# Kernel optimization log

Hardware: AMD Instinct MI355X
Metric: run time of the kernel (lower is better)

The kernel has to match this reference:

```python
"""Hybrid decoder trunk: DEPTH layers of a Griffin-style gated parallel mixer block
(multi-scale causal pooling branch + HGRN2 gated linear recurrence branch),
followed by cross-attention into a fixed memory and a SwiGLU FFN.

Inputs:
  x   : (BATCH, SEQ, D_MODEL) float32 residual stream
  mem : (BATCH, MEM_LEN, D_MODEL) float32 memory tokens
  plus per-layer parameters stacked along a leading DEPTH axis.
Output:
  (BATCH, SEQ, D_MODEL) final-RMSNorm'd residual stream.
"""
import jax, jax.numpy as jnp
from jax import lax
import numpy as np

D_MODEL = 2048
BATCH = 4
SEQ = 2048
DEPTH = 4

MEM_LEN = 256
EPS = 1e-6
POOL_DIM = D_MODEL // 2
POOL_WINDOWS = (2, 4, 8, 16)
POOL_GROUPS = len(POOL_WINDOWS)
POOL_GROUP_DIM = POOL_DIM // POOL_GROUPS
HGRN_DIM = D_MODEL // 2
HGRN_EXPAND = 128
HGRN_HEADS = HGRN_DIM // HGRN_EXPAND
HGRN_KEY_DIM = HGRN_EXPAND
HGRN_VAL_DIM = HGRN_DIM // HGRN_HEADS
FORGET_DIM = HGRN_HEADS * HGRN_KEY_DIM
CHUNK = 64
X_HEADS = 4
X_HEAD_DIM = D_MODEL // X_HEADS
D_FF = -(-(8 * D_MODEL) // (3 * 256)) * 256
IN_COLS = POOL_DIM + 2 * FORGET_DIM + 2 * HGRN_DIM + 2 * D_MODEL
IN_SPLITS = (
    POOL_DIM,
    POOL_DIM + FORGET_DIM,
    POOL_DIM + 2 * FORGET_DIM,
    POOL_DIM + 2 * FORGET_DIM + HGRN_DIM,
    POOL_DIM + 2 * FORGET_DIM + 2 * HGRN_DIM,
    POOL_DIM + 2 * FORGET_DIM + 2 * HGRN_DIM + D_MODEL,
)


def rmsnorm(x, gain):
    x32 = x.astype(jnp.float32)
    y = x32 * lax.rsqrt(jnp.mean(x32 * x32, axis=-1, keepdims=True) + EPS)
    return (y * gain.astype(jnp.float32)).astype(x.dtype)


def causal_multiscale_pool(a, w_group, scale):
    """a: (B,S,POOL_DIM). Group g: trailing mean over POOL_WINDOWS[g] positions
    (count excludes positions before the sequence start) minus the token itself,
    then per-group linear map (G,Dg,Dg) and per-channel scale (POOL_DIM,)."""
    B_, S_, _ = a.shape
    a32 = a.astype(jnp.float32)
    csum = jnp.pad(jnp.cumsum(a32, axis=1), ((0, 0), (1, 0), (0, 0)))
    t = np.arange(S_)
    outs = []
    for g, w in enumerate(POOL_WINDOWS):
        lo, hi = g * POOL_GROUP_DIM, (g + 1) * POOL_GROUP_DIM
        c = csum[..., lo:hi]
        start = np.maximum(t + 1 - w, 0)
        count = jnp.asarray(np.minimum(t + 1, w).astype(np.float32))[None, :, None]
        window_mean = (c[:, 1:] - c[:, start]) / count
        outs.append(window_mean - a32[..., lo:hi])
    pooled = jnp.stack(outs, axis=2).astype(a.dtype)
    mixed = jnp.einsum('bsgc,gcd->bsgd', pooled, w_group)
    return mixed.reshape(B_, S_, POOL_DIM) * scale


def hgrn2_chunked(q, k, v, log_f):
    """Chunkwise gated linear recurrence with per-key-channel decay.
    q,k,log_f: (B,S,H,K); v: (B,S,H,V), float32.
    S_t = diag(f_t) S_{t-1} + k_t v_t^T ; o_t = S_t^T q_t."""
    B_, S_, H, K = q.shape
    V = v.shape[-1]
    nc = S_ // CHUNK

    def to_chunks(z):
        return z.reshape(B_, nc, CHUNK, H, z.shape[-1]).transpose(1, 0, 3, 2, 4)

    qc, kc, vc, gc = to_chunks(q), to_chunks(k), to_chunks(v), to_chunks(log_f)
    causal = jnp.tril(jnp.ones((CHUNK, CHUNK), dtype=bool))

    def step(state, inp):
        q_, k_, v_, g_ = inp
        b = jnp.cumsum(g_, axis=2)
        rel = b[:, :, :, None, :] - b[:, :, None, :, :]
        decay = jnp.exp(jnp.where(causal[:, :, None], rel, -jnp.inf))
        scores = jnp.einsum('bhtsk,bhsk->bhts', decay * q_[:, :, :, None, :], k_)
        o_intra = jnp.einsum('bhts,bhsv->bhtv', scores, v_)
        o_inter = jnp.einsum('bhtk,bhkv->bhtv', q_ * jnp.exp(b), state)
        b_last = b[:, :, -1:, :]
        k_dec = k_ * jnp.exp(b_last - b)
        new_state = state * jnp.exp(b_last[:, :, 0, :])[..., None] \
            + jnp.einsum('bhsk,bhsv->bhkv', k_dec, v_)
        return new_state, o_intra + o_inter

    state0 = jnp.zeros((B_, H, K, V), jnp.float32)
    _, o = lax.scan(step, state0, (qc, kc, vc, gc))
    return o.transpose(1, 0, 3, 2, 4).reshape(B_, S_, H, V)


def hgrn2_branch(z_q, z_f, z_i, z_og, lb, norm_gain):
    """HGRN2 token mixer on its column slice. lb: (FORGET_DIM,) lower bound in [0,1)."""
    B_, S_, _ = z_q.shape
    dt = z_i.dtype
    zf = z_f.astype(jnp.float32)
    lb = lb.astype(jnp.float32)
    q = jax.nn.silu(z_q.astype(jnp.float32))
    log_f = jnp.logaddexp(jnp.log(lb), jnp.log1p(-lb) + jax.nn.log_sigmoid(zf))
    k = (1.0 - lb) * jax.nn.sigmoid(-zf)
    shp_k = (B_, S_, HGRN_HEADS, HGRN_KEY_DIM)
    o = hgrn2_chunked(q.reshape(shp_k), k.reshape(shp_k),
                      z_i.astype(jnp.float32).reshape(B_, S_, HGRN_HEADS, HGRN_VAL_DIM),
                      log_f.reshape(shp_k))
    o = o * lax.rsqrt(jnp.mean(o * o, axis=-1, keepdims=True) + EPS)
    o = o.reshape(B_, S_, HGRN_DIM) * norm_gain.astype(jnp.float32)
    return (o * jax.nn.silu(z_og.astype(jnp.float32))).astype(dt)


def memory_cross_attention(h, mem_n, w_q, w_kv, w_o):
    B_, S_, _ = h.shape
    M_ = mem_n.shape[1]
    q = (h @ w_q).reshape(B_, S_, X_HEADS, X_HEAD_DIM)
    k, v = jnp.split(mem_n @ w_kv, 2, axis=-1)
    k = k.reshape(B_, M_, X_HEADS, X_HEAD_DIM)
    v = v.reshape(B_, M_, X_HEADS, X_HEAD_DIM)
    s = jnp.einsum('bshd,bmhd->bhsm', q, k).astype(jnp.float32) * (X_HEAD_DIM ** -0.5)
    p = jax.nn.softmax(s, axis=-1).astype(h.dtype)
    o = jnp.einsum('bhsm,bmhd->bshd', p, v).reshape(B_, S_, D_MODEL)
    return o @ w_o


def swiglu(h, w_in, w_out):
    g, u = jnp.split(h @ w_in, 2, axis=-1)
    return (jax.nn.silu(g) * u) @ w_out


def setup_inputs(seed: int = 0) -> dict:
    key = jax.random.key(seed)
    ks = jax.random.split(key, 24)
    f32 = jnp.float32

    def nrm(k, shape, fan_in):
        return jax.random.normal(k, shape, f32) * (fan_in ** -0.5)

    def gain(k, shape):
        return 1.0 + 0.02 * jax.random.normal(k, shape, f32)

    return {
        "x": jax.random.normal(ks[0], (BATCH, SEQ, D_MODEL), f32),
        "mem": jax.random.normal(ks[1], (BATCH, MEM_LEN, D_MODEL), f32),
        "w_in": nrm(ks[2], (DEPTH, D_MODEL, IN_COLS), D_MODEL),
        "w_pool_group": nrm(ks[3], (DEPTH, POOL_GROUPS, POOL_GROUP_DIM, POOL_GROUP_DIM), POOL_GROUP_DIM),
        "pool_scale": gain(ks[4], (DEPTH, POOL_DIM)),
        "hgrn_lower_bounds": 0.1 * jax.random.normal(ks[5], (DEPTH, FORGET_DIM), f32),
        "hgrn_norm": gain(ks[6], (DEPTH, HGRN_DIM)),
        "w_branch_pool": nrm(ks[7], (DEPTH, POOL_DIM, D_MODEL), POOL_DIM),
        "w_branch_hgrn": nrm(ks[8], (DEPTH, HGRN_DIM, D_MODEL), HGRN_DIM),
        "w_mix_out": nrm(ks[9], (DEPTH, D_MODEL, D_MODEL), D_MODEL),
        "norm_mix": gain(ks[10], (DEPTH, D_MODEL)),
        "norm_mem": gain(ks[11], (DEPTH, D_MODEL)),
        "norm_cross": gain(ks[12], (DEPTH, D_MODEL)),
        "w_xq": nrm(ks[13], (DEPTH, D_MODEL, D_MODEL), D_MODEL),
        "w_xkv": nrm(ks[14], (DEPTH, D_MODEL, 2 * D_MODEL), D_MODEL),
        "w_xo": nrm(ks[15], (DEPTH, D_MODEL, D_MODEL), D_MODEL),
        "norm_ffn": gain(ks[16], (DEPTH, D_MODEL)),
        "w_ffn_in": nrm(ks[17], (DEPTH, D_MODEL, 2 * D_FF), D_MODEL),
        "w_ffn_out": nrm(ks[18], (DEPTH, D_FF, D_MODEL), D_FF),
        "norm_final": gain(ks[19], (D_MODEL,)),
    }


def reference(x, mem, w_in, w_pool_group, pool_scale, hgrn_lower_bounds, hgrn_norm,
              w_branch_pool, w_branch_hgrn, w_mix_out, norm_mix, norm_mem, norm_cross,
              w_xq, w_xkv, w_xo, norm_ffn, w_ffn_in, w_ffn_out, norm_final):
    lb_all = jnp.cumsum(jax.nn.softmax(hgrn_lower_bounds.astype(jnp.float32), axis=0), axis=0)
    lb_all = lb_all - lb_all[0:1]
    h = x
    for l in range(DEPTH):
        u = rmsnorm(h, norm_mix[l])
        z = u @ w_in[l]
        z_pool, z_q, z_f, z_i, z_og, z_ga, z_gb = jnp.split(z, IN_SPLITS, axis=-1)
        a_out = causal_multiscale_pool(z_pool, w_pool_group[l], pool_scale[l])
        b_out = hgrn2_branch(z_q, z_f, z_i, z_og, lb_all[l], hgrn_norm[l])
        merged = jax.nn.sigmoid(z_ga) * (a_out @ w_branch_pool[l]) \
            + jax.nn.sigmoid(z_gb) * (b_out @ w_branch_hgrn[l])
        h = h + merged @ w_mix_out[l]
        mem_n = rmsnorm(mem, norm_mem[l])
        h = h + memory_cross_attention(rmsnorm(h, norm_cross[l]), mem_n,
                                       w_xq[l], w_xkv[l], w_xo[l])
        h = h + swiglu(rmsnorm(h, norm_ffn[l]), w_ffn_in[l], w_ffn_out[l])
    return rmsnorm(h, norm_final)
```

## Files before the change

### kernel.hip

```cpp
#include <hip/hip_runtime.h>
#include <cstdio>
#include <cstdint>

#ifndef MK_PER_PHASE
#define MK_PER_PHASE 0
#endif

#define LAS __attribute__((address_space(3)))
#define GAS __attribute__((address_space(1)))
typedef unsigned short bf16_t;
typedef short bf16x8 __attribute__((ext_vector_type(8)));
typedef float f32x4 __attribute__((ext_vector_type(4)));
typedef unsigned u32x4 __attribute__((ext_vector_type(4)));
typedef unsigned u32x2 __attribute__((ext_vector_type(2)));

constexpr int DM = 2048, NB = 4, SEQ = 2048, DEPTH = 4, MEML = 256;
constexpr int MROWS = NB * SEQ;
constexpr int MEMROWS = NB * MEML;
constexpr int PD = 1024, HDIM = 1024, XH = 4, XHD = 512, DFF = 5632, INC = 9216;
constexpr float EPS = 1e-6f;
constexpr float LOG2E = 1.4426950408889634f;

typedef __bf16 bf16x2_t __attribute__((ext_vector_type(2)));
typedef float f32x2_t __attribute__((ext_vector_type(2)));
__device__ __forceinline__ unsigned cvt_pk_bf16(float lo, float hi) { const f32x2_t v = {lo, hi}; const bf16x2_t r = __builtin_convertvector(v, bf16x2_t); return __builtin_bit_cast(unsigned, r); }
__device__ __forceinline__ float bf_lo(unsigned w) { return __uint_as_float(w << 16); }
__device__ __forceinline__ float bf_hi(unsigned w) { return __uint_as_float(w & 0xffff0000u); }
__device__ __forceinline__ float bf2f(bf16_t h) { return __uint_as_float(((unsigned)h) << 16); }
__device__ __forceinline__ bf16_t f2bf(float f) { return (bf16_t)(cvt_pk_bf16(f, 0.f) & 0xffffu); }
__device__ __forceinline__ float ex2(float x) { return __builtin_amdgcn_exp2f(x); }
__device__ __forceinline__ float rcpf_(float x) { return __builtin_amdgcn_rcpf(x); }
__device__ __forceinline__ float sigm(float z) { return rcpf_(1.0f + ex2(-z * LOG2E)); }
__device__ __forceinline__ void st_bf16x8(bf16_t* p, const f32x4 a, const f32x4 b) {
    u32x4 w; w.x = cvt_pk_bf16(a[0], a[1]); w.y = cvt_pk_bf16(a[2], a[3]); w.z = cvt_pk_bf16(b[0], b[1]); w.w = cvt_pk_bf16(b[2], b[3]);
    *(u32x4*)p = w;
}
__device__ __forceinline__ void ld_bf16x8(const bf16_t* p, f32x4& a, f32x4& b) {
    const u32x4 w = *(const u32x4*)p;
    a = (f32x4){bf_lo(w.x), bf_hi(w.x), bf_lo(w.y), bf_hi(w.y)}; b = (f32x4){bf_lo(w.z), bf_hi(w.z), bf_lo(w.w), bf_hi(w.w)};
}

namespace pg8 {
constexpr int BM = 256, BK = 64, HALF = 128, HTB = HALF * BK * 2, STAGE_BYTES = 8 * HTB, NXCD = 8, WGM = 8;
__host__ __device__ __forceinline__ int lds_byte(int r, int c) { const int st = (r >> 4) * 2 + (c >> 5), rr = r & 15, cc = c & 31, ob = rr * 64 + cc * 2; return st * 1024 + (ob ^ (((ob >> 9) & 1) << 5)); }
__host__ __device__ __forceinline__ void stage_rc(int b, int& R, int& C) { const int st = b / 1024, sb = b % 1024, swz = sb ^ (((sb >> 9) & 1) << 5); R = (st >> 1) * 16 + swz / 64; C = (st & 1) * 32 + (swz % 64) / 2; }
__host__ __device__ __forceinline__ int perm32(int rho) { const int n = rho >> 4, i = rho & 15; return 8 * (i >> 2) + 4 * n + (i & 3); }

struct Unit { int pm, pn; long aoff, boff; };
struct Gemm { const bf16_t* A; const bf16_t* Bt; int lda, ldb, K; };

struct Sched {
    int nM, nN, nwg, G, c, a_sh, b_sh, mode, i0, i1; long a_pm, a_pn, b_pm, b_pn;
    __device__ __forceinline__ void init(int nM_, int nN_, int G_, int c_, long apm, long apn, int ash, long bpm, int bsh, long bpn) {
        nM = nM_; nN = nN_; nwg = nM * nN; G = G_; c = c_; mode = 0; i0 = 0; i1 = 1 << 20; a_pm = apm; a_pn = apn; a_sh = ash; b_pm = bpm; b_sh = bsh; b_pn = bpn; }
    __device__ __forceinline__ void init_plain(int nM_, int nN_, int G_, int c_, int lda, int ldb) { init(nM_, nN_, G_, c_, (long)BM * lda * 2, 0, 0, 0, 0, (long)BM * ldb * 2); }
    __device__ __forceinline__ bool next(int i, Unit& u) const {
        if (i + i0 >= i1) return false;
        const long L = (long)(i + i0) * G + c; if (L >= nwg) return false;
        int wgid = (int)L; { const int q = nwg / NXCD, r = nwg % NXCD, xcd = wgid % NXCD, off = wgid / NXCD; wgid = (xcd < r ? xcd * (q + 1) : r * (q + 1) + (xcd - r) * q) + off; }
        const int nig = WGM * nN, gid = wgid / nig, fm = gid * WGM, gsz = (nM - fm) < WGM ? (nM - fm) : WGM;
        u.pm = fm + ((wgid % nig) % gsz); u.pn = (wgid % nig) / gsz;
        u.aoff = (long)u.pm * a_pm + (long)(u.pn >> a_sh) * a_pn; u.boff = (long)(u.pm >> b_sh) * b_pm + (long)u.pn * b_pn;
        if (mode == 1) {
            u.aoff = (long)(u.pm >> 2) * (256L * 16384 * 2) + (long)(u.pm & 3) * 1024; u.boff = (long)(u.pm & 3) * 1024 + (long)u.pn * (256L * 2048 * 2); }
        else if (mode == 2) {
            u.aoff = (long)(u.pm & 7) * (256L * 2048 * 2) + (long)u.pn * 1024; u.boff = (long)(u.pm >> 3) * (256L * 16384 * 2) + (long)u.pn * 1024; }
        return true;
    }
};

template <class Epi, bool ALIGN_EPI = true>
__device__ __forceinline__ void gemm_phase(LAS unsigned char* lds, const Gemm g, const Sched& S, const Epi& E) {
    int tid = threadIdx.x; asm volatile("" : "+v"(tid));
    const int wid = __builtin_amdgcn_readfirstlane(tid >> 6), lane = tid & 63, wr = wid >> 2, wc = wid & 3, fr = lane & 15, fq = lane >> 4;
    int K = g.K; asm volatile("" : "+s"(K));
    const int nt = K / BK;
    unsigned voffA[2], voffB[2];
#pragma unroll
    for (int i = 0; i < 2; ++i) { int R, C; stage_rc(tid * 16 + i * 8192, R, C); const int Rb = (R & ~31) + perm32(R & 31);
        voffA[i] = (unsigned)(R * g.lda + C) * 2u; voffB[i] = (unsigned)(Rb * g.ldb + C) * 2u; }
    const size_t kstep = (size_t)(BK * 2);
    const size_t hstepA = (size_t)HALF * g.lda * 2, hstepB = (size_t)HALF * g.ldb * 2;
    const unsigned ldsw = (unsigned)wid * 1024u;
    const int aoff = lds_byte(wr * 64 + fr, fq * 8), boff = lds_byte(wc * 32 + fr, fq * 8);
#define PG8_SA(b, h) (((b) * 2 + (h)) * HTB)
#define PG8_SB(b, h) ((4 + (b) * 2 + (h)) * HTB)
#define PG8_STAGE(bufoff, gbase, voff) do { _Pragma("unroll") for (int _i = 0; _i < 2; ++_i) \
        __builtin_amdgcn_global_load_lds((const unsigned*)((const char*)(gbase) + (voff)[_i]), (LAS unsigned*)(lds + (bufoff) + ldsw + _i * 8192), 16, 0, 0); } while (0)
#define PG8_LDA(dst, b, h) do { _Pragma("unroll") for (int m = 0; m < 4; ++m) _Pragma("unroll") for (int k = 0; k < 2; ++k) dst[m][k] = *(const LAS bf16x8*)(lds + PG8_SA(b, h) + aoff + m * 2048 + k * 1024); } while (0)
#define PG8_LDB(dst, b, h) do { _Pragma("unroll") for (int n = 0; n < 2; ++n) _Pragma("unroll") for (int k = 0; k < 2; ++k) dst[n][k] = *(const LAS bf16x8*)(lds + PG8_SB(b, h) + boff + n * 2048 + k * 1024); } while (0)
#define PG8_MMA(ai, bj, At, Bt) do { __builtin_amdgcn_s_setprio(1); _Pragma("unroll") for (int m = 0; m < 4; ++m) _Pragma("unroll") for (int n = 0; n < 2; ++n) _Pragma("unroll") for (int k = 0; k < 2; ++k) \
        acc[ai][bj][m][n] = __builtin_amdgcn_mfma_f32_16x16x32_bf16(Bt[n][k], At[m][k], acc[ai][bj][m][n], 0, 0, 0); __builtin_amdgcn_s_setprio(0); } while (0)
#define PG8_WAIT_V(n) asm volatile("s_waitcnt vmcnt(" #n ")" ::: "memory")
#define PG8_WAIT_L(n) asm volatile("s_waitcnt lgkmcnt(" #n ")" ::: "memory")
#define PG8_BAR __builtin_amdgcn_s_barrier()
#define PG8_SCHED __builtin_amdgcn_sched_barrier(0)
    Unit cur, nxt; int ui = 0;
    if (!S.next(0, cur)) return;
    f32x4 acc[2][2][4][2];
#pragma unroll
    for (int a = 0; a < 2; ++a)
#pragma unroll
        for (int b = 0; b < 2; ++b)
#pragma unroll
            for (int m = 0; m < 4; ++m)
#pragma unroll
                for (int n = 0; n < 2; ++n) acc[a][b][m][n] = (f32x4){0.f, 0.f, 0.f, 0.f};
    bf16x8 At[4][2], B0[2][2], B1[2][2];
    const char* cA = (const char*)g.A + cur.aoff; const char* cB = (const char*)g.Bt + cur.boff;
    PG8_STAGE(PG8_SB(0, 0), cB, voffB); PG8_STAGE(PG8_SB(0, 1), cB + hstepB, voffB); PG8_STAGE(PG8_SA(0, 0), cA, voffA); PG8_STAGE(PG8_SA(0, 1), cA + hstepA, voffA);
    if (wr == 1) PG8_BAR;
    PG8_WAIT_V(2); PG8_BAR;
    PG8_STAGE(PG8_SB(1, 0), cB + kstep, voffB); PG8_STAGE(PG8_SA(1, 0), cA + kstep, voffA); PG8_STAGE(PG8_SB(1, 1), cB + hstepB + kstep, voffB);
    PG8_WAIT_V(6); PG8_BAR;
    for (;;) {
        const bool has_next = S.next(ui + 1, nxt);
        const char* nA = has_next ? (const char*)g.A + nxt.aoff : cA; const char* nB = has_next ? (const char*)g.Bt + nxt.boff : cB;
        for (int hh = 0; hh < (Epi::HAS_MID ? 2 : 1); ++hh) {
        if constexpr (Epi::HAS_MID) { if (hh == 1) { int le = lane; asm volatile("" : "+v"(le)); E.mid(acc, cur, wr, wc, le & 15, le >> 4); } }
        const int t_lo = Epi::HAS_MID ? hh * (nt >> 1) : 0, t_hi = Epi::HAS_MID ? (hh + 1) * (nt >> 1) : nt;
        for (int t = t_lo; t < t_hi; t += 2) {
            const bool last = (t == nt - 2);
            const char* a1 = cA + (size_t)(t + 1) * kstep;
            const char* a2 = last ? nA : cA + (size_t)(t + 2) * kstep; const char* b2 = last ? nB : cB + (size_t)(t + 2) * kstep;
            const char* a3 = a2 + kstep; const char* b3 = b2 + kstep;
            PG8_LDB(B0, 0, 0); PG8_LDB(B1, 0, 1); PG8_SCHED; PG8_LDA(At, 0, 0); PG8_STAGE(PG8_SA(1, 1), a1 + hstepA, voffA);
            PG8_WAIT_V(8); PG8_WAIT_L(0); PG8_BAR; PG8_MMA(0, 0, At, B0); PG8_MMA(0, 1, At, B1); PG8_BAR; PG8_SCHED;
            PG8_LDA(At, 0, 1); PG8_STAGE(PG8_SB(0, 0), b2, voffB); PG8_STAGE(PG8_SB(0, 1), b2 + hstepB, voffB); PG8_STAGE(PG8_SA(0, 0), a2, voffA);
            PG8_WAIT_V(8); PG8_WAIT_L(0); PG8_BAR; PG8_MMA(1, 0, At, B0); PG8_MMA(1, 1, At, B1); PG8_BAR; PG8_SCHED;
            PG8_LDB(B0, 1, 0); PG8_LDB(B1, 1, 1); PG8_SCHED; PG8_LDA(At, 1, 0); PG8_STAGE(PG8_SA(0, 1), a2 + hstepA, voffA);
            PG8_WAIT_V(8); PG8_WAIT_L(0); PG8_BAR; PG8_MMA(0, 0, At, B0); PG8_MMA(0, 1, At, B1); PG8_BAR; PG8_SCHED;
            PG8_LDA(At, 1, 1); PG8_STAGE(PG8_SB(1, 0), b3, voffB); PG8_STAGE(PG8_SB(1, 1), b3 + hstepB, voffB); PG8_STAGE(PG8_SA(1, 0), a3, voffA);
            PG8_WAIT_V(8); PG8_WAIT_L(0); PG8_BAR; PG8_MMA(1, 0, At, B0); PG8_MMA(1, 1, At, B1); PG8_BAR; PG8_SCHED;
        }
        }
        if constexpr (ALIGN_EPI) { if (wr == 0) PG8_BAR; }
        if constexpr (!Epi::AFTER_DRAIN) { int le = lane; asm volatile("" : "+v"(le));
            E(acc, cur, wr, wc, le & 15, le >> 4); }
        if (!has_next) break;
#pragma unroll
        for (int a = 0; a < 2; ++a)
#pragma unroll
            for (int b = 0; b < 2; ++b)
#pragma unroll
                for (int m = 0; m < 4; ++m)
#pragma unroll
                    for (int n = 0; n < 2; ++n) acc[a][b][m][n] = (f32x4){0.f, 0.f, 0.f, 0.f};
        cur = nxt; cA = nA; cB = nB; ++ui;
        if constexpr (ALIGN_EPI) { if (wr == 1) PG8_BAR; }
    }
    PG8_WAIT_V(0);
    if constexpr (!ALIGN_EPI) { if (wr == 0) PG8_BAR; }
    PG8_BAR;
    if constexpr (Epi::AFTER_DRAIN) { int le = lane; asm volatile("" : "+v"(le)); E.fused(acc, cur, wr, wc, le & 15, le >> 4, lds, wid, le); }
#undef PG8_SA
#undef PG8_SB
#undef PG8_STAGE
#undef PG8_LDA
#undef PG8_LDB
#undef PG8_MMA
#undef PG8_WAIT_V
#undef PG8_WAIT_L
#undef PG8_BAR
#undef PG8_SCHED
}

#define ROWG(base, u, ai, m, wr, ld, esz) ((char*)(base) + (size_t)((u).pm * BM + (ai) * HALF + (wr) * 64 + (m) * 16) * (size_t)(ld) * (esz))
__device__ __forceinline__ void load_rstd(const float* SS, const Unit& u, int wr, int fr, int fq, float (&rs)[2][4]) {
    const unsigned loff = (unsigned)((2 * fq) * MROWS + fr) * 4u;
#pragma unroll
    for (int ai = 0; ai < 2; ++ai)
#pragma unroll
        for (int m = 0; m < 4; ++m) { const char* sb = (const char*)(SS + (u.pm * BM + ai * HALF + wr * 64 + m * 16)); const char* sb2 = sb + (size_t)MROWS * 4;
            float s = *(const float*)(sb + loff) + *(const float*)(sb2 + loff);
            s += __shfl_xor(s, 16); s += __shfl_xor(s, 32);
            rs[ai][m] = __builtin_amdgcn_rsqf(s * (1.0f / DM) + EPS); }
}

__host__ __device__ __forceinline__ int zperm(int t) { return (t == 16 || t == 17) ? t + 4 : ((t == 20 || t == 21) ? t - 4 : t); }
struct EpiZ {
    static constexpr bool AFTER_DRAIN = false, HAS_MID = false;
    bf16_t *ZP, *Q, *KK, *V, *OG, *GA, *GB; float* G; const float* SS; const float* LB;
    __device__ __forceinline__ void operator()(const f32x4 (&acc)[2][2][4][2], const Unit& u, int wr, int wc, int fr, int fq) const {
        const int cl = wc * 32 + 8 * fq; const int pn = zperm(u.pn);
        float rs[2][4]; load_rstd(SS, u, wr, fr, fq, rs);
        if (pn >= 8 && pn < 12) {
            const int cb = (pn - 8) * 256 + cl;
            const unsigned lo4 = (unsigned)(fr * HDIM + cb) * 4u, lo2 = (unsigned)(fr * HDIM + cb) * 2u;
#pragma unroll
            for (int bj = 0; bj < 2; ++bj) {
                const f32x4 l0 = *(const f32x4*)(LB + cb + bj * HALF), l1 = *(const f32x4*)(LB + cb + bj * HALF + 4);
#pragma unroll
                for (int ai = 0; ai < 2; ++ai)
#pragma unroll
                    for (int m = 0; m < 4; ++m) { const float r = rs[ai][m];
                        f32x4 gg[2], kk[2];
#pragma unroll
                        for (int n = 0; n < 2; ++n) { const f32x4 lb = n ? l1 : l0;
#pragma unroll
                            for (int j = 0; j < 4; ++j) { float z = acc[ai][bj][m][n][j] * r; z = fminf(fmaxf(z, -80.f), 80.f);
                                const float e = ex2(-z * LOG2E), sg = rcpf_(1.0f + e), om = 1.0f - lb[j];
                                gg[n][j] = __builtin_amdgcn_logf(lb[j] + om * sg); kk[n][j] = om * e * sg; } }
                        char* gb = ROWG(G, u, ai, m, wr, HDIM, 4) + bj * HALF * 4; char* kb = ROWG(KK, u, ai, m, wr, HDIM, 2) + bj * HALF * 2;
                        *(f32x4*)(gb + lo4) = gg[0]; *(f32x4*)(gb + lo4 + 16) = gg[1];
                        st_bf16x8((bf16_t*)(kb + lo2), kk[0], kk[1]); } }
        } else {
            bf16_t* dst; int ld, cb, ty;
            if (pn < 4) { dst = ZP; ld = PD; cb = pn * 256; ty = 0; }
            else if (pn < 8) { dst = Q; ld = HDIM; cb = (pn - 4) * 256; ty = 1; }
            else if (pn < 16) { dst = V; ld = HDIM; cb = (pn - 12) * 256; ty = 0; }
            else if (pn < 20) { dst = OG; ld = HDIM; cb = (pn - 16) * 256; ty = 1; }
            else if (pn < 28) { dst = GA; ld = DM; cb = (pn - 20) * 256; ty = 2; }
            else { dst = GB; ld = DM; cb = (pn - 28) * 256; ty = 2; }
            const unsigned loff = (unsigned)(fr * ld + cb + cl) * 2u;
#define EPZ_LOOP(BODY) _Pragma("unroll") for (int ai = 0; ai < 2; ++ai) _Pragma("unroll") for (int m = 0; m < 4; ++m) { const float r = rs[ai][m]; const float rn = -r * LOG2E; (void)rn; char* rb = ROWG(dst, u, ai, m, wr, ld, 2); \
                _Pragma("unroll") for (int bj = 0; bj < 2; ++bj) { f32x4 v[2]; _Pragma("unroll") for (int n = 0; n < 2; ++n) { const f32x4 a = acc[ai][bj][m][n]; BODY } \
                    st_bf16x8((bf16_t*)(rb + loff + bj * HALF * 2), v[0], v[1]); } }
            if (ty == 0) { EPZ_LOOP( v[n] = a * r; ) }
            else if (ty == 1) { EPZ_LOOP( const f32x4 t = a * rn; f32x4 e; e[0] = ex2(t[0]); e[1] = ex2(t[1]); e[2] = ex2(t[2]); e[3] = ex2(t[3]); const f32x4 d = e + 1.0f;
                                          f32x4 sg; sg[0] = rcpf_(d[0]); sg[1] = rcpf_(d[1]); sg[2] = rcpf_(d[2]); sg[3] = rcpf_(d[3]); v[n] = (a * r) * sg; ) }
            else { EPZ_LOOP( const f32x4 t = a * rn; f32x4 e; e[0] = ex2(t[0]); e[1] = ex2(t[1]); e[2] = ex2(t[2]); e[3] = ex2(t[3]); const f32x4 d = e + 1.0f;
                             f32x4 sg; sg[0] = rcpf_(d[0]); sg[1] = rcpf_(d[1]); sg[2] = rcpf_(d[2]); sg[3] = rcpf_(d[3]); v[n] = sg; ) }
#undef EPZ_LOOP
        }
    }
};
struct EpiRowScale {
    static constexpr bool AFTER_DRAIN = false, HAS_MID = false;
    bf16_t* O; int ldc; const float* SS; const float* RS; float cst;
    __device__ __forceinline__ void operator()(const f32x4 (&acc)[2][2][4][2], const Unit& u, int wr, int wc, int fr, int fq) const {
        const unsigned loff = (unsigned)(fr * ldc + u.pn * BM + wc * 32 + 8 * fq) * 2u;
        float rs[2][4];
        if (SS) load_rstd(SS, u, wr, fr, fq, rs);
        else {
#pragma unroll
            for (int ai = 0; ai < 2; ++ai)
#pragma unroll
                for (int m = 0; m < 4; ++m) rs[ai][m] = *(const float*)((const char*)(RS + (u.pm * BM + ai * HALF + wr * 64 + m * 16)) + (unsigned)fr * 4u); }
#pragma unroll
        for (int ai = 0; ai < 2; ++ai)
#pragma unroll
            for (int m = 0; m < 4; ++m) { const float r = rs[ai][m] * cst; char* rb = ROWG(O, u, ai, m, wr, ldc, 2);
#pragma unroll
                for (int bj = 0; bj < 2; ++bj) st_bf16x8((bf16_t*)(rb + loff + bj * HALF * 2), acc[ai][bj][m][0] * r, acc[ai][bj][m][1] * r); }
    }
};
struct EpiColScale {
    static constexpr bool AFTER_DRAIN = false, HAS_MID = false;
    bf16_t* O; int ldc; const float* CS;
    __device__ __forceinline__ void operator()(const f32x4 (&acc)[2][2][4][2], const Unit& u, int wr, int wc, int fr, int fq) const {
        const int col0 = u.pn * BM + wc * 32 + 8 * fq; const unsigned loff = (unsigned)(fr * ldc + col0) * 2u;
        f32x4 cs[2][2];
#pragma unroll
        for (int bj = 0; bj < 2; ++bj)
#pragma unroll
            for (int n = 0; n < 2; ++n) cs[bj][n] = CS ? *(const f32x4*)(CS + col0 + bj * HALF + 4 * n) : (f32x4){1.f, 1.f, 1.f, 1.f};
#pragma unroll
        for (int ai = 0; ai < 2; ++ai)
#pragma unroll
            for (int m = 0; m < 4; ++m) { char* rb = ROWG(O, u, ai, m, wr, ldc, 2);
#pragma unroll
                for (int bj = 0; bj < 2; ++bj) st_bf16x8((bf16_t*)(rb + loff + bj * HALF * 2), acc[ai][bj][m][0] * cs[bj][0], acc[ai][bj][m][1] * cs[bj][1]); }
    }
};
struct EpiFfn {
    static constexpr bool AFTER_DRAIN = false, HAS_MID = false;
    bf16_t* ACT; const float* SS;
    __device__ __forceinline__ void operator()(const f32x4 (&acc)[2][2][4][2], const Unit& u, int wr, int wc, int fr, int fq) const {
        const unsigned loff = (unsigned)(fr * DFF + u.pn * HALF + wc * 32 + 8 * fq) * 2u;
        float rs[2][4]; load_rstd(SS, u, wr, fr, fq, rs);
#pragma unroll
        for (int ai = 0; ai < 2; ++ai)
#pragma unroll
            for (int m = 0; m < 4; ++m) { const float r = rs[ai][m], rn = -r * LOG2E, rr = r * r; f32x4 v[2]; char* rb = ROWG(ACT, u, ai, m, wr, DFF, 2);
#pragma unroll
                for (int n = 0; n < 2; ++n) { const f32x4 g = acc[ai][0][m][n], up = acc[ai][1][m][n]; const f32x4 t = g * rn;
                    f32x4 e; e[0] = ex2(t[0]); e[1] = ex2(t[1]); e[2] = ex2(t[2]); e[3] = ex2(t[3]); const f32x4 d = e + 1.0f;
                    f32x4 sg; sg[0] = rcpf_(d[0]); sg[1] = rcpf_(d[1]); sg[2] = rcpf_(d[2]); sg[3] = rcpf_(d[3]);
                    v[n] = ((g * up) * rr) * sg; }
                st_bf16x8((bf16_t*)(rb + loff), v[0], v[1]); }
    }
};
struct EpiBranch {
    static constexpr bool AFTER_DRAIN = false, HAS_MID = true;
    bf16_t* O; const bf16_t* GA; const bf16_t* GB;
    __device__ __forceinline__ void mid(f32x4 (&acc)[2][2][4][2], const Unit& u, int wr, int wc, int fr, int fq) const {
        const unsigned loff = (unsigned)(fr * DM + u.pn * BM + wc * 32 + 8 * fq) * 2u;
#pragma unroll
        for (int ai = 0; ai < 2; ++ai) {
            u32x4 ga[4][2], gb[4][2];
#pragma unroll
            for (int m = 0; m < 4; ++m) { const char* pa = ROWG(GA, u, ai, m, wr, DM, 2); const char* pb = ROWG(GB, u, ai, m, wr, DM, 2);
#pragma unroll
                for (int bj = 0; bj < 2; ++bj) { ga[m][bj] = *(const u32x4*)(pa + loff + bj * HALF * 2); gb[m][bj] = *(const u32x4*)(pb + loff + bj * HALF * 2); } }
#pragma unroll
            for (int m = 0; m < 4; ++m)
#pragma unroll
                for (int bj = 0; bj < 2; ++bj) { const u32x4 a = ga[m][bj], g = gb[m][bj];
                    const f32x4 a0 = {bf_lo(a.x), bf_hi(a.x), bf_lo(a.y), bf_hi(a.y)}, a1 = {bf_lo(a.z), bf_hi(a.z), bf_lo(a.w), bf_hi(a.w)};
                    const f32x4 b0 = {bf_lo(g.x), bf_hi(g.x), bf_lo(g.y), bf_hi(g.y)}, b1 = {bf_lo(g.z), bf_hi(g.z), bf_lo(g.w), bf_hi(g.w)};
#pragma unroll
                    for (int j = 0; j < 4; ++j) { acc[ai][bj][m][0][j] *= a0[j] * rcpf_(b0[j]); acc[ai][bj][m][1][j] *= a1[j] * rcpf_(b1[j]); } }
            asm volatile("" ::: "memory"); }
    }
    __device__ __forceinline__ void operator()(const f32x4 (&acc)[2][2][4][2], const Unit& u, int wr, int wc, int fr, int fq) const {
        const unsigned loff = (unsigned)(fr * DM + u.pn * BM + wc * 32 + 8 * fq) * 2u;
        u32x4 gb[2][4][2];
#pragma unroll
        for (int ai = 0; ai < 2; ++ai)
#pragma unroll
            for (int m = 0; m < 4; ++m) { const char* pb = ROWG(GB, u, ai, m, wr, DM, 2);
#pragma unroll
                for (int bj = 0; bj < 2; ++bj) gb[ai][m][bj] = *(const u32x4*)(pb + loff + bj * HALF * 2); }
#pragma unroll
        for (int ai = 0; ai < 2; ++ai)
#pragma unroll
            for (int m = 0; m < 4; ++m) { char* ob = ROWG(O, u, ai, m, wr, DM, 2);
#pragma unroll
                for (int bj = 0; bj < 2; ++bj) { const u32x4 g = gb[ai][m][bj];
                    const f32x4 b0 = {bf_lo(g.x), bf_hi(g.x), bf_lo(g.y), bf_hi(g.y)}, b1 = {bf_lo(g.z), bf_hi(g.z), bf_lo(g.w), bf_hi(g.w)};
                    st_bf16x8((bf16_t*)(ob + loff + bj * HALF * 2), acc[ai][bj][m][0] * b0, acc[ai][bj][m][1] * b1); } }
    }
};
struct EpiRes {
    static constexpr bool AFTER_DRAIN = true, HAS_MID = false;
    bf16_t* HB; float* SS;
    __device__ __forceinline__ void fused(f32x4 (&acc)[2][2][4][2], const Unit& u, int wr, int wc, int fr, int fq, LAS unsigned char* lds, int wid, int lane) const {
        LAS float* P = (LAS float*)lds;
        const unsigned lo2 = (unsigned)(fr * DM + u.pn * BM + wc * 32 + 8 * fq) * 2u;
        u32x4 hv[2][4][2];
#pragma unroll
        for (int ai = 0; ai < 2; ++ai)
#pragma unroll
            for (int m = 0; m < 4; ++m) { const char* hb2 = ROWG(HB, u, ai, m, wr, DM, 2);
#pragma unroll
                for (int bj = 0; bj < 2; ++bj) hv[ai][m][bj] = *(const u32x4*)(hb2 + lo2 + bj * HALF * 2); }
#pragma unroll
        for (int ai = 0; ai < 2; ++ai)
#pragma unroll
            for (int m = 0; m < 4; ++m) { const int rl = ai * HALF + wr * 64 + m * 16 + fr; char* hb2 = ROWG(HB, u, ai, m, wr, DM, 2); float s = 0.f;
#pragma unroll
                for (int bj = 0; bj < 2; ++bj) { const u32x4 w = hv[ai][m][bj];
                    const f32x4 h0 = (f32x4){bf_lo(w.x), bf_hi(w.x), bf_lo(w.y), bf_hi(w.y)} + acc[ai][bj][m][0], h1 = (f32x4){bf_lo(w.z), bf_hi(w.z), bf_lo(w.w), bf_hi(w.w)} + acc[ai][bj][m][1];
                    st_bf16x8((bf16_t*)(hb2 + lo2 + bj * HALF * 2), h0, h1);
                    s += (h0[0] * h0[0] + h0[1] * h0[1]) + (h0[2] * h0[2] + h0[3] * h0[3]) + (h1[0] * h1[0] + h1[1] * h1[1]) + (h1[2] * h1[2] + h1[3] * h1[3]); }
                s += __shfl_xor(s, 16); s += __shfl_xor(s, 32);
                if (fq == 0) P[rl * 4 + wc] = s; }
        asm volatile("s_waitcnt lgkmcnt(0)" ::: "memory"); __builtin_amdgcn_s_barrier(); asm volatile("" ::: "memory");
        const int tid = wid * 64 + lane;
        if (tid < 256) { const f32x4 p = *(const LAS f32x4*)(P + tid * 4); SS[(size_t)u.pn * MROWS + u.pm * BM + tid] = (p[0] + p[1]) + (p[2] + p[3]); }
        asm volatile("s_waitcnt lgkmcnt(0)" ::: "memory"); __builtin_amdgcn_s_barrier(); asm volatile("" ::: "memory");
    }
};
struct EpiSoftmax {
    static constexpr bool AFTER_DRAIN = true, HAS_MID = false;
    bf16_t* P; int ldc; const float* SS; float cst;
    __device__ __forceinline__ void fused(f32x4 (&acc)[2][2][4][2], const Unit& u, int wr, int wc, int fr, int fq, LAS unsigned char* lds, int wid, int lane) const {
        LAS float* X1 = (LAS float*)lds; LAS float* X2 = (LAS float*)(lds + 4096);
        const unsigned loff = (unsigned)(fr * ldc + u.pn * BM + wc * 32 + 8 * fq) * 2u;
        float rs[2][4]; load_rstd(SS, u, wr, fr, fq, rs);
#pragma unroll
        for (int ai = 0; ai < 2; ++ai)
#pragma unroll
            for (int m = 0; m < 4; ++m) { const int rl = ai * HALF + wr * 64 + m * 16 + fr; const float r = rs[ai][m] * cst; float mx = -3.0e38f;
#pragma unroll
                for (int bj = 0; bj < 2; ++bj)
#pragma unroll
                    for (int n = 0; n < 2; ++n)
#pragma unroll
                        for (int j = 0; j < 4; ++j) { const float v = acc[ai][bj][m][n][j] * r; acc[ai][bj][m][n][j] = v; mx = fmaxf(mx, v); }
                mx = fmaxf(mx, __shfl_xor(mx, 16)); mx = fmaxf(mx, __shfl_xor(mx, 32));
                if (fq == 0) X1[rl * 4 + wc] = mx; }
        asm volatile("s_waitcnt lgkmcnt(0)" ::: "memory"); __builtin_amdgcn_s_barrier(); asm volatile("" ::: "memory");
#pragma unroll
        for (int ai = 0; ai < 2; ++ai)
#pragma unroll
            for (int m = 0; m < 4; ++m) { const int rl = ai * HALF + wr * 64 + m * 16 + fr; const f32x4 q = *(const LAS f32x4*)(X1 + rl * 4);
                const float mx = fmaxf(fmaxf(q[0], q[1]), fmaxf(q[2], q[3])) * LOG2E; float s = 0.f;
#pragma unroll
                for (int bj = 0; bj < 2; ++bj)
#pragma unroll
                    for (int n = 0; n < 2; ++n)
#pragma unroll
                        for (int j = 0; j < 4; ++j) { const float e = ex2(acc[ai][bj][m][n][j] * LOG2E - mx); acc[ai][bj][m][n][j] = e; s += e; }
                s += __shfl_xor(s, 16); s += __shfl_xor(s, 32);
                if (fq == 0) X2[rl * 4 + wc] = s; }
        asm volatile("s_waitcnt lgkmcnt(0)" ::: "memory"); __builtin_amdgcn_s_barrier(); asm volatile("" ::: "memory");
#pragma unroll
        for (int ai = 0; ai < 2; ++ai)
#pragma unroll
            for (int m = 0; m < 4; ++m) { const int rl = ai * HALF + wr * 64 + m * 16 + fr; const f32x4 q = *(const LAS f32x4*)(X2 + rl * 4);
                const float inv = 1.0f / ((q[0] + q[1]) + (q[2] + q[3])); char* rb = ROWG(P, u, ai, m, wr, ldc, 2);
#pragma unroll
                for (int bj = 0; bj < 2; ++bj) st_bf16x8((bf16_t*)(rb + loff + bj * HALF * 2), acc[ai][bj][m][0] * inv, acc[ai][bj][m][1] * inv); }
        asm volatile("s_waitcnt lgkmcnt(0)" ::: "memory"); __builtin_amdgcn_s_barrier(); asm volatile("" ::: "memory");
    }
};
}

constexpr size_t MiB = 1u << 20;
constexpr size_t WS_CTL = 0, CTL_ZERO_BYTES = 1 * MiB;
constexpr size_t WS_LB = 1 * MiB;
constexpr size_t WS_RSM = 1 * MiB + 64 * 1024;
constexpr size_t WS_SS = 1 * MiB + 128 * 1024;
constexpr size_t WS_SSQ = 2 * MiB;
constexpr size_t WS_WL = 4 * MiB;
constexpr size_t WL_WIN = 0, WL_WG = 36 * MiB, WL_WBR = 37 * MiB, WL_WMIX = 45 * MiB, WL_WXQ = 53 * MiB, WL_WXO = 61 * MiB, WL_WFI = 69 * MiB, WL_WFO = 113 * MiB, WL_SIZE = 135 * MiB;
constexpr size_t WS_WK = WS_WL + 4 * WL_SIZE;
constexpr size_t WS_WV = WS_WK + 32 * MiB;
constexpr size_t WS_HB = WS_WV + 32 * MiB;
constexpr size_t WS_ZP = WS_HB + 32 * MiB;
constexpr size_t WS_Q = WS_ZP + 16 * MiB;
constexpr size_t WS_KK = WS_Q + 16 * MiB;
constexpr size_t WS_V = WS_KK + 16 * MiB;
constexpr size_t WS_G = WS_V + 16 * MiB;
constexpr size_t WS_OG = WS_G + 32 * MiB;
constexpr size_t WS_GA = WS_OG + 16 * MiB;
constexpr size_t WS_GB = WS_GA + 32 * MiB;
constexpr size_t WS_POOLED = WS_GB + 32 * MiB;
constexpr size_t WS_AB = WS_POOLED + 16 * MiB;
constexpr size_t WS_ORAW = WS_AB + 32 * MiB;
constexpr size_t WS_MERGED = WS_ORAW + 16 * MiB;
constexpr size_t WS_P = WS_MERGED + 32 * MiB;
constexpr size_t WS_ACT = WS_P + 16 * MiB;
constexpr size_t WS_KVB = WS_ACT + 88 * MiB;
constexpr size_t WS_MQ = WS_KVB + 32 * MiB;
constexpr size_t WS_VW = WS_MQ + 64 * MiB;
constexpr size_t WS_MEMB = WS_VW + 64 * MiB;
constexpr size_t WS_HIMG = WS_MEMB + 4 * MiB;
constexpr size_t WS_HVEC = WS_HIMG + 52 * MiB;
constexpr size_t WS_END = WS_HVEC + 1 * MiB;
constexpr int CW_BAR = 4096;

constexpr int RING_BYTES = 131072, LDS_BYTES = 163840, LDSCTL_OFF = LDS_BYTES - 1024, MISC_OFF = LDSCTL_OFF + 320;
constexpr int NWAVES = 8;

#define XB_TMO      128
#define XB_XCNT(j)  (256  + 64 * (j))
#define XB_XSUB(j)  (1280 + 64 * (j))
#define XB_XGEN(j)  (2304 + 64 * (j))
#define XB_TOP      3328
#define XB_TOPGEN   3392
#define XCD_BAR_WORDS 3456
#define XB_SPIN_CAP (1u << 18)
__device__ __forceinline__ unsigned xb_ld(unsigned* p)              { return __hip_atomic_load(p, __ATOMIC_RELAXED, __HIP_MEMORY_SCOPE_AGENT); }
__device__ __forceinline__ unsigned xb_add(unsigned* p, unsigned v) { return __hip_atomic_fetch_add(p, v, __ATOMIC_RELAXED, __HIP_MEMORY_SCOPE_AGENT); }
__device__ __forceinline__ unsigned xb_xcc_id() { return (unsigned)__builtin_amdgcn_s_getreg((3 << 11) | 20) & 0xFu; }
#define XB_SPIN(cond, bar) do { unsigned _sp = 0; while (cond) { __builtin_amdgcn_s_sleep(1); \
    if ((++_sp & 255u) == 0u) { if (xb_ld(&(bar)[XB_TMO])) break; if (_sp > XB_SPIN_CAP) { atomicAdd(&(bar)[XB_TMO], 1u); break; } } } } while (0)
struct XcdBarrier { unsigned* bar; unsigned x; volatile LAS unsigned* st; };
__device__ __forceinline__ XcdBarrier xcd_barrier_post(unsigned* bar, volatile LAS unsigned* st) {
    XcdBarrier b; b.bar = bar; b.x = xb_xcc_id(); b.st = st;
    if (threadIdx.x == 0) (void)xb_add(&bar[XB_XCNT(b.x)], 1u);
    return b;
}
__device__ __forceinline__ void xcd_barrier_complete(unsigned* bar, unsigned x, unsigned& nloc, unsigned& nx) {
    const unsigned G = gridDim.x * gridDim.y * gridDim.z;
    unsigned sum, cnt, mine, sp = 0u;
    for (;;) {
        sum = 0u; cnt = 0u; mine = 0u;
#pragma unroll
        for (unsigned j = 0; j < 16; ++j) { const unsigned c = xb_ld(&bar[XB_XCNT(j)]); sum += c; cnt += (c > 0u) ? 1u : 0u; mine = (j == x) ? c : mine; }
        if (sum == G) break;
        __builtin_amdgcn_s_sleep(1);
        if ((++sp & 255u) == 0u) { if (xb_ld(&bar[XB_TMO])) break; if (sp > XB_SPIN_CAP) { atomicAdd(&bar[XB_TMO], 1u); break; } }
    }
    nloc = mine > 0u ? mine : 1u; nx = cnt > 0u ? cnt : 1u;
}
__device__ __forceinline__ void xcd_barrier(const XcdBarrier& b) {
    asm volatile("s_waitcnt vmcnt(0)" ::: "memory");
    __syncthreads();
    if (threadIdx.x == 0) {
        unsigned* bar = b.bar;
        __builtin_amdgcn_s_waitcnt(0);
        unsigned nloc = b.st[0], nx = b.st[1];
        if (nloc == 0u) { xcd_barrier_complete(bar, b.x, nloc, nx); b.st[0] = nloc; b.st[1] = nx; }
        const unsigned old = xb_add(&bar[XB_XSUB(b.x)], 1u);
        const unsigned gen = old / nloc;
        if (old + 1u == (gen + 1u) * nloc) {
            __builtin_amdgcn_fence(__ATOMIC_RELEASE, "agent");
            asm volatile("s_waitcnt vmcnt(0)" ::: "memory");
            const unsigned og = xb_add(&bar[XB_TOP], 1u);
            const unsigned tg = og / nx;
            if (og + 1u == (tg + 1u) * nx) xb_add(&bar[XB_TOPGEN], 1u);
            else XB_SPIN(xb_ld(&bar[XB_TOPGEN]) == tg, bar);
            __builtin_amdgcn_fence(__ATOMIC_ACQUIRE, "agent");
            xb_add(&bar[XB_XGEN(b.x)], 1u);
            asm volatile("s_waitcnt vmcnt(0)" ::: "memory");
        } else {
            XB_SPIN(xb_ld(&bar[XB_XGEN(b.x)]) == gen, bar);
            __builtin_amdgcn_fence(__ATOMIC_ACQUIRE, "agent");
            asm volatile("s_waitcnt vmcnt(0)" ::: "memory");
        }
    }
    __syncthreads();
}

struct Frame {
    LAS unsigned char* lds;
    int vcu, G;
    const float* const* in; float* out; unsigned char* ws;
};
#define LDS_WAIT() asm volatile("s_waitcnt lgkmcnt(0)" ::: "memory")
__device__ __forceinline__ int opaque_tid() { int t = threadIdx.x; asm volatile("" : "+v"(t)); return t; }
__device__ __forceinline__ unsigned char* opq(unsigned char* p) { asm volatile("" : "+s"(p)); return p; }
#define PHASE_IDS() const int tid = opaque_tid(), lane = tid & 63, wave = __builtin_amdgcn_readfirstlane(tid >> 6); (void)lane; (void)wave
__device__ __forceinline__ float wave_sum(float v) {
#pragma unroll
    for (int o = 1; o < 64; o <<= 1) v += __shfl_xor(v, o);
    return v;
}

constexpr int IT_WIN = 32 * 144, IT_WG = 64, IT_BR = 16 * 32, IT_SQ = 32 * 32, IT_FI = 32 * 176, IT_FO = 88 * 32;
constexpr int IT_LAYER = IT_WIN + IT_WG + 2 * IT_BR + 5 * IT_SQ + IT_FI + IT_FO;
constexpr int CV_N1 = 8096, CV_N3 = 1024, CV_N2 = 8096, CV_SLOT = CV_N1 + CV_N3 + CV_N2;
constexpr int CV_L0_LATE_LO = 2 * IT_SQ + IT_WIN + IT_WG + 2 * IT_BR + IT_SQ, CV_L0_LATE_HI = CV_L0_LATE_LO + IT_FI + IT_FO;
static_assert(CV_SLOT <= IT_LAYER - 2 * IT_SQ, "the K/V weight items (last in a layer) always belong to the prologue");
struct CvtJob { const float* W; const float* gain; bf16_t* WT; int src_ld, dst_ld, k0, n0, dst_col, plain; long dst_row; };
__device__ __forceinline__ void cvt_decode(const float* const* in, unsigned char* ws, int l, int r, CvtJob& j) {
    unsigned char* wl = ws + WS_WL + (size_t)l * WL_SIZE;
    j.gain = nullptr; j.dst_col = 0; j.src_ld = DM; j.dst_ld = DM; j.plain = 0;
    if (r < IT_SQ) { const int kb = r / 32, nb = r % 32; j.W = in[13] + (size_t)l * DM * DM; j.gain = in[12] + l * DM; j.WT = (bf16_t*)(wl + WL_WXQ); j.k0 = 64 * kb; j.n0 = 64 * nb; j.dst_row = 0; j.plain = 1; return; } r -= IT_SQ;
    if (r < IT_SQ) { const int kb = r / 32, nb = r % 32; j.W = in[15] + (size_t)l * DM * DM; j.WT = (bf16_t*)(wl + WL_WXO); j.k0 = 64 * kb; j.n0 = 64 * nb; j.dst_row = 64 * nb; return; } r -= IT_SQ;
    if (r < IT_WIN) { const int kb = r / 144, nb = r % 144; j.W = in[2] + (size_t)l * DM * INC; j.src_ld = INC; j.gain = in[10] + l * DM; j.WT = (bf16_t*)(wl + WL_WIN); j.k0 = 64 * kb; j.n0 = 64 * nb; j.dst_row = 256 * pg8::zperm(nb >> 2) + 64 * (nb & 3); return; } r -= IT_WIN;
    if (r < IT_WG) { const int g = r / 16, rr = r % 16, kb = rr / 4, nb = rr % 4; j.W = in[3] + (size_t)(l * 4 + g) * 256 * 256; j.src_ld = 256; j.WT = (bf16_t*)(wl + WL_WG); j.dst_ld = 256; j.k0 = 64 * kb; j.n0 = 64 * nb; j.dst_row = g * 256 + 64 * nb; return; } r -= IT_WG;
    if (r < IT_BR) { const int kb = r / 32, nb = r % 32; j.W = in[7] + (size_t)l * PD * DM; j.WT = (bf16_t*)(wl + WL_WBR); j.k0 = 64 * kb; j.n0 = 64 * nb; j.dst_row = 64 * nb; return; } r -= IT_BR;
    if (r < IT_BR) { const int kb = r / 32, nb = r % 32; j.W = in[8] + (size_t)l * HDIM * DM; j.WT = (bf16_t*)(wl + WL_WBR); j.k0 = 64 * kb; j.n0 = 64 * nb; j.dst_row = 64 * nb; j.dst_col = PD; return; } r -= IT_BR;
    if (r < IT_SQ) { const int kb = r / 32, nb = r % 32; j.W = in[9] + (size_t)l * DM * DM; j.WT = (bf16_t*)(wl + WL_WMIX); j.k0 = 64 * kb; j.n0 = 64 * nb; j.dst_row = 64 * nb; return; } r -= IT_SQ;
    if (r < IT_FI) { const int kb = r / 176, nb = r % 176, n0 = 64 * nb, s = n0 / DFF, jj = n0 % DFF; j.W = in[17] + (size_t)l * DM * 2 * DFF; j.src_ld = 2 * DFF; j.gain = in[16] + l * DM; j.WT = (bf16_t*)(wl + WL_WFI);
        j.k0 = 64 * kb; j.n0 = n0; j.dst_row = 256 * (jj / 128) + 128 * s + (jj % 128); return; } r -= IT_FI;
    if (r < IT_FO) { const int kb = r / 32, nb = r % 32; j.W = in[18] + (size_t)l * DFF * DM; j.WT = (bf16_t*)(wl + WL_WFO); j.dst_ld = DFF; j.k0 = 64 * kb; j.n0 = 64 * nb; j.dst_row = 64 * nb; return; } r -= IT_FO;
    if (r < IT_SQ) { const int kb = r / 32, nb = r % 32; j.W = in[14] + (size_t)l * DM * 2 * DM; j.src_ld = 2 * DM; j.gain = in[11] + l * DM; j.WT = (bf16_t*)(ws + WS_WK); j.k0 = 64 * kb; j.n0 = 64 * nb; j.dst_row = (long)l * DM + 64 * nb; return; } r -= IT_SQ;
    { const int kb = r / 32, nb = r % 32; j.W = in[14] + (size_t)l * DM * 2 * DM + DM; j.src_ld = 2 * DM; j.gain = in[11] + l * DM; j.WT = (bf16_t*)(ws + WS_WV); j.k0 = 64 * kb; j.n0 = 64 * nb; j.dst_row = (long)l * DM + 64 * nb; }
}
__device__ __forceinline__ void cvt_load(const CvtJob& j, f32x4 (&v)[16], int lane) {
    const int kr = lane >> 4, n4 = lane & 15;
#pragma unroll
    for (int i = 0; i < 16; ++i) v[i] = __builtin_nontemporal_load((const f32x4*)(j.W + (size_t)(j.k0 + 4 * i + kr) * j.src_ld + j.n0 + 4 * n4));
}
__device__ __forceinline__ void cvt_store(const CvtJob& j, const f32x4 (&v)[16], LAS float* scr, int lane) {
    const int kr = lane >> 4, n4 = lane & 15, c = lane & 3;
    if (j.plain) {
#pragma unroll
        for (int i = 0; i < 16; ++i) { const int k = j.k0 + 4 * i + kr; const float g = j.gain ? j.gain[k] : 1.0f; const f32x4 x = v[i] * g;
            u32x2 w; w.x = cvt_pk_bf16(x[0], x[1]); w.y = cvt_pk_bf16(x[2], x[3]);
            __builtin_nontemporal_store(w, (u32x2*)(j.WT + (size_t)k * j.dst_ld + j.dst_col + j.n0 + 4 * n4)); }
        return;
    }
#pragma unroll
    for (int h = 0; h < 2; ++h) {
#pragma unroll
        for (int i = 0; i < 8; ++i) { LAS float* s = scr + (4 * i + kr) * 65 + 4 * n4; const f32x4 x = v[8 * h + i]; s[0] = x[0]; s[1] = x[1]; s[2] = x[2]; s[3] = x[3]; }
        f32x4 g0 = {1.f, 1.f, 1.f, 1.f}, g1 = g0;
        if (j.gain) { g0 = *(const f32x4*)(j.gain + j.k0 + 32 * h + 8 * c); g1 = *(const f32x4*)(j.gain + j.k0 + 32 * h + 8 * c + 4); }
        LDS_WAIT(); asm volatile("" ::: "memory");
#pragma unroll
        for (int it = 0; it < 4; ++it) { const int n = 16 * it + (lane >> 2); const LAS float* s = scr + (8 * c) * 65 + n;
            u32x4 o; o.x = cvt_pk_bf16(s[0 * 65] * g0[0], s[1 * 65] * g0[1]); o.y = cvt_pk_bf16(s[2 * 65] * g0[2], s[3 * 65] * g0[3]);
            o.z = cvt_pk_bf16(s[4 * 65] * g1[0], s[5 * 65] * g1[1]); o.w = cvt_pk_bf16(s[6 * 65] * g1[2], s[7 * 65] * g1[3]);
            __builtin_nontemporal_store(o, (u32x4*)(j.WT + (size_t)(j.dst_row + n) * j.dst_ld + j.dst_col + j.k0 + 32 * h + 8 * c)); }
        LDS_WAIT(); asm volatile("" ::: "memory");
    }
}
__device__ __forceinline__ void p_cvt_slot(Frame& F, int l, int first, int count, int part, int nparts) {
    PHASE_IDS();
    LAS float* scr = (LAS float*)(F.lds + wave * 16384);
    unsigned char* ws = opq(F.ws);
    const int step = nparts * NWAVES;
    CvtJob ja, jb; f32x4 va[16], vb[16];
    int r = part * NWAVES + wave;
    if (r < count) { cvt_decode(F.in, ws, l, first + r, ja); cvt_load(ja, va, lane); }
    while (r < count) {
        const int r2 = r + step;
        if (r2 < count) { cvt_decode(F.in, ws, l, first + r2, jb); cvt_load(jb, vb, lane); }
        cvt_store(ja, va, scr, lane);
        if (r2 >= count) break;
        const int r3 = r2 + step;
        if (r3 < count) { cvt_decode(F.in, ws, l, first + r3, ja); cvt_load(ja, va, lane); }
        cvt_store(jb, vb, scr, lane);
        r = r3;
    }
}
__device__ __forceinline__ void cvt_one(const float* const* in, unsigned char* ws, int l, int r, LAS float* scr, int lane) {
    CvtJob j; f32x4 v[16]; cvt_decode(in, ws, l, r, j); cvt_load(j, v, lane); cvt_store(j, v, scr, lane);
}
__device__ __forceinline__ void p_prologue(Frame& F) {
    PHASE_IDS();
    LAS float* scr = (LAS float*)(F.lds + wave * 16384);
    const int gw = F.vcu * NWAVES + wave, NGW = F.G * NWAVES;
    unsigned char* ws = F.ws;
    for (int c = blockIdx.x * 512 + tid; c < HDIM; c += F.G * 512) {
        const float* hl = F.in[5]; float v[4], mx = -3.0e38f;
#pragma unroll
        for (int l = 0; l < 4; ++l) { v[l] = hl[l * HDIM + c]; mx = fmaxf(mx, v[l]); }
        float s = 0.f;
#pragma unroll
        for (int l = 0; l < 4; ++l) { v[l] = expf(v[l] - mx); s += v[l]; }
        const float inv = 1.0f / s; float* LB = (float*)(ws + WS_LB); float cs = 0.f;
        LB[c] = 0.f;
#pragma unroll
        for (int l = 1; l < 4; ++l) { cs += v[l] * inv; LB[l * HDIM + c] = cs; }
    }
    {
        const float* x = F.in[0]; bf16_t* HB = (bf16_t*)(ws + WS_HB); float* SS = (float*)(ws + WS_SS);
        for (int m = gw; m < MROWS; m += NGW) {
            const f32x4* xr = (const f32x4*)(x + (size_t)m * DM) + lane; u32x2* br = (u32x2*)(HB + (size_t)m * DM) + lane;
#pragma unroll
            for (int j = 0; j < 8; ++j) { const f32x4 v = xr[64 * j]; u32x2 w; w.x = cvt_pk_bf16(v[0], v[1]); w.y = cvt_pk_bf16(v[2], v[3]); br[64 * j] = w;
                const float s = wave_sum((v[0] * v[0] + v[1] * v[1]) + (v[2] * v[2] + v[3] * v[3])); if (lane == 0) SS[(size_t)j * MROWS + m] = s; }
        }
        const float* mem = F.in[1]; bf16_t* MB = (bf16_t*)(ws + WS_MEMB); float* RSM = (float*)(ws + WS_RSM);
        for (int m = gw; m < MEMROWS; m += NGW) {
            const f32x4* xr = (const f32x4*)(mem + (size_t)m * DM) + lane; u32x2* br = (u32x2*)(MB + (size_t)m * DM) + lane; float s = 0.f;
#pragma unroll
            for (int j = 0; j < 8; ++j) { const f32x4 v = xr[64 * j]; u32x2 w; w.x = cvt_pk_bf16(v[0], v[1]); w.y = cvt_pk_bf16(v[2], v[3]); br[64 * j] = w; s += (v[0] * v[0] + v[1] * v[1]) + (v[2] * v[2] + v[3] * v[3]); }
            s = wave_sum(s); if (lane == 0) RSM[m] = __builtin_amdgcn_rsqf(s * (1.0f / DM) + EPS);
        }
    }
    {
        constexpr int REST = IT_LAYER - CV_SLOT, NIT = IT_LAYER + (DEPTH - 1) * REST;
        for (int it = gw; it < NIT; it += NGW) {
            int l = 0, r = it;
            if (it >= IT_LAYER) { const int j = it - IT_LAYER; l = 1 + j / REST; r = CV_SLOT + j % REST; }
            if (l == 0 && r >= CV_L0_LATE_LO && r < CV_L0_LATE_HI) continue;
            cvt_one(F.in, ws, l, r, scr, lane);
        }
    }
}

__device__ __forceinline__ void p_pool(Frame& F) {
    PHASE_IDS();
    const bf16_t* ZP = (const bf16_t*)(opq(F.ws) + WS_ZP); bf16_t* PO = (bf16_t*)(opq(F.ws) + WS_POOLED);
    for (int id = F.vcu * 512 + tid; id < (MROWS / 8) * 128; id += F.G * 512) {
        const int cg = id & 127, run = id >> 7, r0 = run * 8, t0 = r0 & (SEQ - 1), w = 2 << (cg >> 5);
        f32x4 s0 = {0.f, 0.f, 0.f, 0.f}, s1 = {0.f, 0.f, 0.f, 0.f};
        for (int j = 1; j < w; ++j) if (t0 - j >= 0) { f32x4 a, b; ld_bf16x8(ZP + (size_t)(r0 - j) * PD + 8 * cg, a, b); s0 += a; s1 += b; }
#pragma unroll
        for (int i = 0; i < 8; ++i) { const int t = t0 + i; f32x4 a, b; ld_bf16x8(ZP + (size_t)(r0 + i) * PD + 8 * cg, a, b); s0 += a; s1 += b;
            const float inv = 1.0f / (float)((t + 1) < w ? (t + 1) : w);
            st_bf16x8(PO + (size_t)(r0 + i) * PD + 8 * cg, s0 * inv - a, s1 * inv - b);
            if (t - w + 1 >= 0) { f32x4 c, d; ld_bf16x8(ZP + (size_t)(r0 + i - w + 1) * PD + 8 * cg, c, d); s0 -= c; s1 -= d; } }
    }
}

typedef float hg_f32x2 __attribute__((ext_vector_type(2)));
template <int CTRL> __device__ __forceinline__ float dpp_t(float v) { return __builtin_bit_cast(float, __builtin_amdgcn_mov_dpp(__builtin_bit_cast(int, v), CTRL, 0xf, 0xf, true)); }
#define dpp_f(v, ctrl) dpp_t<ctrl>(v)
constexpr int HG_IMG_BYTES = 53248, HG_IQP = 0, HG_IKP = 17408, HG_IKD = 34816;
constexpr int HG_TOT = 0;
constexpr int HS_IMG = 0, HS_VT = 2 * HG_IMG_BYTES, HS_PS = HS_VT + 3 * 2304, HS_ST = HS_PS + 2 * 9216, HS_OI = HS_ST + 3 * 4352, HS_END = HS_OI + 2 * 4096;
static_assert(HS_END <= LDSCTL_OFF, "hgrn scan LDS map");
#define HG_BAR() do { asm volatile("s_waitcnt lgkmcnt(0)" ::: "memory"); __builtin_amdgcn_s_barrier(); asm volatile("" ::: "memory"); } while (0)
__device__ __forceinline__ void hgp_load(const float* G, const bf16_t* Q, const bf16_t* KK, int unit, int wave, int lane, hg_f32x2 (&g)[8], unsigned (&q2)[8], unsigned (&k2)[8]) {
    const int b = unit >> 8, h = (unit >> 5) & 7, c = unit & 31;
    const size_t rb = (size_t)b * SEQ + (size_t)c * 64, colb = (size_t)h * 128 + 2 * lane;
#pragma unroll
    for (int i = 0; i < 8; ++i) { const size_t o = (rb + 8 * wave + i) * HDIM + colb; g[i] = *(const hg_f32x2*)(G + o); q2[i] = *(const unsigned*)(Q + o); k2[i] = *(const unsigned*)(KK + o); }
}
__device__ __forceinline__ void hgp_unit(unsigned char* IMG, float* VEC, LAS unsigned char* L, int unit, int par, int wave, int lane, const hg_f32x2 (&g)[8], const unsigned (&q2)[8], const unsigned (&k2)[8]) {
    hg_f32x2 p[8]; p[0] = g[0];
#pragma unroll
    for (int i = 1; i < 8; ++i) p[i] = p[i - 1] + g[i];
    LAS unsigned char* T = L + HG_TOT + par * 4096;
    *(LAS hg_f32x2*)(T + (wave * 128 + 2 * lane) * 4) = p[7];
    HG_BAR();
    hg_f32x2 offs = {0.f, 0.f}, bmid = {0.f, 0.f}, bl = {0.f, 0.f};
#pragma unroll
    for (int s = 0; s < 8; ++s) { const hg_f32x2 ts = *(const LAS hg_f32x2*)(T + (s * 128 + 2 * lane) * 4); if (s < wave) offs += ts; if (s < 4) bmid += ts; bl += ts; }
    const float cd0 = ex2(bl.x - bmid.x), cd1 = ex2(bl.y - bmid.y);
    unsigned char* img = IMG + (size_t)unit * HG_IMG_BYTES;
    float kd0[8], kd1[8];
#pragma unroll
    for (int i = 0; i < 8; ++i) { const int t = 8 * wave + i; const hg_f32x2 x = offs + p[i] - bmid;
        const float qa = bf_lo(q2[i]), qb = bf_hi(q2[i]), ka = bf_lo(k2[i]), kb = bf_hi(k2[i]);
        const float ep0 = ex2(fminf(x.x, 126.f)), ep1 = ex2(fminf(x.y, 126.f)), ek0 = ex2(fminf(-x.x, 126.f)), ek1 = ex2(fminf(-x.y, 126.f));
        kd0[i] = ka * ek0 * cd0; kd1[i] = kb * ek1 * cd1;
        *(unsigned*)(img + HG_IQP + t * 272 + lane * 4) = cvt_pk_bf16(qa * ep0, qb * ep1);
        *(unsigned*)(img + HG_IKP + t * 272 + lane * 4) = cvt_pk_bf16(ka * ek0, kb * ek1); }
    u32x4 w0, w1;
    w0.x = cvt_pk_bf16(kd0[0], kd0[1]); w0.y = cvt_pk_bf16(kd0[2], kd0[3]); w0.z = cvt_pk_bf16(kd0[4], kd0[5]); w0.w = cvt_pk_bf16(kd0[6], kd0[7]);
    w1.x = cvt_pk_bf16(kd1[0], kd1[1]); w1.y = cvt_pk_bf16(kd1[2], kd1[3]); w1.z = cvt_pk_bf16(kd1[4], kd1[5]); w1.w = cvt_pk_bf16(kd1[6], kd1[7]);
    *(u32x4*)(img + HG_IKD + (2 * lane) * 144 + wave * 16) = w0; *(u32x4*)(img + HG_IKD + (2 * lane + 1) * 144 + wave * 16) = w1;
    if (wave == 0) { hg_f32x2 d; d.x = ex2(bl.x); d.y = ex2(bl.y); *(hg_f32x2*)(VEC + (size_t)unit * 256 + 2 * lane) = d;
                     hg_f32x2 ci; ci.x = ex2(bmid.x); ci.y = ex2(bmid.y); *(hg_f32x2*)(VEC + (size_t)unit * 256 + 128 + 2 * lane) = ci; }
}
__device__ __forceinline__ void p_hgrn_pre(Frame& F) {
    PHASE_IDS();
    const bf16_t* Q = (const bf16_t*)(opq(F.ws) + WS_Q); const bf16_t* KK = (const bf16_t*)(opq(F.ws) + WS_KK); const float* G = (const float*)(opq(F.ws) + WS_G);
    unsigned char* IMG = opq(F.ws) + WS_HIMG; float* VEC = (float*)(opq(F.ws) + WS_HVEC);
    hg_f32x2 ga[8], gb[8]; unsigned qa[8], qb[8], ka[8], kb[8];
    int u = blockIdx.x;
    if (u < 1024) hgp_load(G, Q, KK, u, wave, lane, ga, qa, ka);
    while (u < 1024) {
        const int u2 = u + F.G;
        if (u2 < 1024) hgp_load(G, Q, KK, u2, wave, lane, gb, qb, kb);
        hgp_unit(IMG, VEC, F.lds, u, 0, wave, lane, ga, qa, ka);
        if (u2 >= 1024) break;
        const int u3 = u2 + F.G;
        if (u3 < 1024) hgp_load(G, Q, KK, u3, wave, lane, ga, qa, ka);
        hgp_unit(IMG, VEC, F.lds, u2, 1, wave, lane, gb, qb, kb);
        u = u3;
    }
    HG_BAR();
}
struct HgCtx { const bf16_t* V; const unsigned char* IMG; const float* VEC; bf16_t* ORAW; float* SSQ; LAS unsigned char* L; int tid, lane, wave, lr, lq, b, h, vs, ubase; };
__device__ __forceinline__ void hgs_dma(const HgCtx& X, int c, int buf) {
    const unsigned char* src = X.IMG + (size_t)(X.ubase + c) * HG_IMG_BYTES + X.lane * 16;
#pragma nounroll
    for (int i = 0; i < 13; ++i) { const int j = X.wave + 4 * i;
        __builtin_amdgcn_global_load_lds((const unsigned*)(src + j * 1024), (LAS unsigned*)(X.L + HS_IMG + buf * HG_IMG_BYTES + j * 1024), 16, 0, 0); }
}
__device__ __forceinline__ unsigned hgs_vload(const HgCtx& X, int c) {
    const int cc = c < SEQ / 64 ? c : SEQ / 64 - 1;
    return *(const unsigned*)(X.V + ((size_t)X.b * SEQ + (size_t)cc * 64 + (X.tid >> 3)) * HDIM + X.h * 128 + X.vs * 16 + 2 * (X.tid & 7));
}
__device__ __forceinline__ f32x4 hgs_vec(const HgCtx& X, int c, int tile, int which) {
    const int cc = c < SEQ / 64 ? c : SEQ / 64 - 1;
    return *(const f32x4*)(X.VEC + (size_t)(X.ubase + cc) * 256 + which * 128 + 16 * tile + 4 * X.lq);
}
template <int K3>
__device__ __forceinline__ void hgs_step(const HgCtx& X, int c, unsigned& v2r, f32x4& dd0r, f32x4& dd1r, f32x4& ci0r, f32x4& ci1r, f32x4& st0, f32x4& st1) {
    LAS unsigned char* L = X.L; const int wave = X.wave, lr = X.lr, lq = X.lq, tid = X.tid;
    const int par = c & 1; const bool main_on = c < SEQ / 64;
    LAS unsigned char* IM = L + HS_IMG + par * HG_IMG_BYTES; LAS unsigned char* VT = L + HS_VT + K3 * 2304;
    if (wave < 4) asm volatile("s_waitcnt vmcnt(0)" ::: "memory");
    if (main_on) { const unsigned v2 = v2r; const int s = tid >> 3, vp = tid & 7; *(LAS bf16_t*)(VT + (2 * vp) * 144 + s * 2) = (bf16_t)(v2 & 0xffffu); *(LAS bf16_t*)(VT + (2 * vp + 1) * 144 + s * 2) = (bf16_t)(v2 >> 16); }
    HG_BAR();
    const unsigned v2n = hgs_vload(X, c + 3);
    if (wave < 4) {
        if (c + 1 < SEQ / 64) hgs_dma(X, c + 1, par ^ 1);
        if (main_on) {
            LAS unsigned char* PS = L + HS_PS + par * 9216;
#pragma unroll
            for (int k = 0; k < 3; ++k) {
                int tt, sx; bool on = true;
                if (wave == 0) { tt = k < 2 ? 3 : 0; sx = k < 2 ? k : 0; }
                else if (wave == 1) { tt = k < 2 ? 3 : 1; sx = k < 2 ? 2 + k : 0; }
                else if (wave == 2) { tt = k < 2 ? 2 : 1; sx = k < 2 ? k : 1; }
                else { tt = 2; sx = 2; on = (k == 0); }
                if (on) { f32x4 a = {0.f, 0.f, 0.f, 0.f};
#pragma unroll
                    for (int ks = 0; ks < 4; ++ks) { const bf16x8 A = *(const LAS bf16x8*)(IM + HG_IKP + (16 * sx + lr) * 272 + (32 * ks + 8 * lq) * 2), B = *(const LAS bf16x8*)(IM + HG_IQP + (16 * tt + lr) * 272 + (32 * ks + 8 * lq) * 2);
                        a = __builtin_amdgcn_mfma_f32_16x16x32_bf16(A, B, a, 0, 0, 0); }
                    if (sx == tt) {
#pragma unroll
                        for (int r = 0; r < 4; ++r) if (4 * lq + r > lr) a[r] = 0.f; }
                    u32x2 w; w.x = cvt_pk_bf16(a[0], a[1]); w.y = cvt_pk_bf16(a[2], a[3]);
                    *(LAS u32x2*)(PS + (16 * tt + lr) * 144 + (16 * sx + 4 * lq) * 2) = w; } }
        }
    } else {
        const int wq = wave - 4;
        f32x4 dd0n = dd0r, dd1n = dd1r, ci0n = ci0r, ci1n = ci1r;
        if (main_on) {
            { f32x4 a2 = {0.f, 0.f, 0.f, 0.f}; LAS unsigned char* ST = L + HS_ST + K3 * 4352;
#pragma unroll
              for (int ks = 0; ks < 4; ++ks) { const bf16x8 A = *(const LAS bf16x8*)(IM + HG_IQP + (16 * wq + lr) * 272 + (32 * ks + 8 * lq) * 2), B = *(const LAS bf16x8*)(ST + lr * 272 + (32 * ks + 8 * lq) * 2);
                  a2 = __builtin_amdgcn_mfma_f32_16x16x32_bf16(A, B, a2, 0, 0, 0); }
              LAS float* OI = (LAS float*)(L + HS_OI + par * 4096);
#pragma unroll
              for (int r = 0; r < 4; ++r) OI[(16 * wq + 4 * lq + r) * 16 + lr] = a2[r]; }
            { const f32x4 dd0 = dd0r, dd1 = dd1r, ci0 = ci0r, ci1 = ci1r; LAS unsigned char* STn = L + HS_ST + ((K3 + 1) % 3) * 4352;
              st0 = st0 * dd0; st1 = st1 * dd1;
#pragma unroll
              for (int ks = 0; ks < 2; ++ks) { const bf16x8 B = *(const LAS bf16x8*)(VT + lr * 144 + (32 * ks + 8 * lq) * 2);
                  const bf16x8 A0 = *(const LAS bf16x8*)(IM + HG_IKD + (16 * wq + lr) * 144 + (32 * ks + 8 * lq) * 2), A1 = *(const LAS bf16x8*)(IM + HG_IKD + (16 * (wq + 4) + lr) * 144 + (32 * ks + 8 * lq) * 2);
                  st0 = __builtin_amdgcn_mfma_f32_16x16x32_bf16(A0, B, st0, 0, 0, 0); st1 = __builtin_amdgcn_mfma_f32_16x16x32_bf16(A1, B, st1, 0, 0, 0); }
              const f32x4 s0 = st0 * ci0, s1 = st1 * ci1;
              u32x2 w; w.x = cvt_pk_bf16(s0[0], s0[1]); w.y = cvt_pk_bf16(s0[2], s0[3]); *(LAS u32x2*)(STn + lr * 272 + (16 * wq + 4 * lq) * 2) = w;
              w.x = cvt_pk_bf16(s1[0], s1[1]); w.y = cvt_pk_bf16(s1[2], s1[3]); *(LAS u32x2*)(STn + lr * 272 + (16 * (wq + 4) + 4 * lq) * 2) = w; }
            dd0n = hgs_vec(X, c + 3, wq, 0); dd1n = hgs_vec(X, c + 3, wq + 4, 0); ci0n = hgs_vec(X, c + 4, wq, 1); ci1n = hgs_vec(X, c + 4, wq + 4, 1);
        }
        if (c >= 1) {
            LAS unsigned char* PSp = L + HS_PS + (par ^ 1) * 9216; LAS unsigned char* VTp = L + HS_VT + ((K3 + 2) % 3) * 2304; const LAS float* OIp = (const LAS float*)(L + HS_OI + (par ^ 1) * 4096);
            f32x4 a1 = {0.f, 0.f, 0.f, 0.f};
#pragma unroll
            for (int ks = 0; ks < 2; ++ks) { const bf16x8 A = *(const LAS bf16x8*)(PSp + (16 * wq + lr) * 144 + (32 * ks + 8 * lq) * 2), B = *(const LAS bf16x8*)(VTp + lr * 144 + (32 * ks + 8 * lq) * 2);
                a1 = __builtin_amdgcn_mfma_f32_16x16x32_bf16(A, B, a1, 0, 0, 0); }
            const size_t rowb = (size_t)X.b * SEQ + (size_t)(c - 1) * 64;
#pragma unroll
            for (int r = 0; r < 4; ++r) { const size_t row = rowb + 16 * wq + 4 * lq + r; const float o = a1[r] + OIp[(16 * wq + 4 * lq + r) * 16 + lr];
                X.ORAW[row * HDIM + X.h * 128 + X.vs * 16 + lr] = f2bf(o); float ss = o * o;
                ss += dpp_f(ss, 0xB1); ss += dpp_f(ss, 0x4E); ss += dpp_f(ss, 0x141); ss += dpp_f(ss, 0x140);
                if (lr == 0) X.SSQ[row * 64 + X.h * 8 + X.vs] = ss; }
        }
        dd0r = dd0n; dd1r = dd1n; ci0r = ci0n; ci1r = ci1n;
    }
    v2r = v2n;
}
__device__ __forceinline__ void p_hgrn_scan(Frame& F) {
    PHASE_IDS();
    HgCtx X; X.V = (const bf16_t*)(opq(F.ws) + WS_V); X.IMG = opq(F.ws) + WS_HIMG; X.VEC = (const float*)(opq(F.ws) + WS_HVEC);
    X.ORAW = (bf16_t*)(opq(F.ws) + WS_ORAW); X.SSQ = (float*)(opq(F.ws) + WS_SSQ); X.L = F.lds; X.tid = tid; X.lane = lane; X.wave = wave; X.lr = lane & 15; X.lq = lane >> 4;
    for (int unit = F.vcu; unit < 256; unit += F.G) {
        X.vs = unit & 7; X.h = (unit >> 3) & 7; X.b = unit >> 6; X.ubase = (X.b * 8 + X.h) * 32;
        for (int i = tid; i < 4352 / 4; i += 512) ((LAS unsigned*)(X.L + HS_ST))[i] = 0u;
        for (int i = tid; i < 2 * 9216 / 4; i += 512) ((LAS unsigned*)(X.L + HS_PS))[i] = 0u;
        if (wave < 4) hgs_dma(X, 0, 0);
        f32x4 st0 = {0.f, 0.f, 0.f, 0.f}, st1 = st0;
        const int wq = wave & 3;
        unsigned va = hgs_vload(X, 0), vb = hgs_vload(X, 1), vc = hgs_vload(X, 2);
        f32x4 d0a = hgs_vec(X, 0, wq, 0), d1a = hgs_vec(X, 0, wq + 4, 0), c0a = hgs_vec(X, 1, wq, 1), c1a = hgs_vec(X, 1, wq + 4, 1);
        f32x4 d0b = hgs_vec(X, 1, wq, 0), d1b = hgs_vec(X, 1, wq + 4, 0), c0b = hgs_vec(X, 2, wq, 1), c1b = hgs_vec(X, 2, wq + 4, 1);
        f32x4 d0c = hgs_vec(X, 2, wq, 0), d1c = hgs_vec(X, 2, wq + 4, 0), c0c = hgs_vec(X, 3, wq, 1), c1c = hgs_vec(X, 3, wq + 4, 1);
        for (int c = 0; c < SEQ / 64 + 1; c += 3) {
            hgs_step<0>(X, c, va, d0a, d1a, c0a, c1a, st0, st1);
            hgs_step<1>(X, c + 1, vb, d0b, d1b, c0b, c1b, st0, st1);
            hgs_step<2>(X, c + 2, vc, d0c, d1c, c0c, c1c, st0, st1);
        }
        HG_BAR();
    }
}
#undef HG_BAR
__device__ __forceinline__ void p_hgrn_norm(Frame& F, int layer, int part, int nparts) {
    PHASE_IDS();
    const bf16_t* ORAW = (const bf16_t*)(opq(F.ws) + WS_ORAW); const bf16_t* OG = (const bf16_t*)(opq(F.ws) + WS_OG); const float* SSQ = (const float*)(opq(F.ws) + WS_SSQ);
    const float* gain = F.in[6] + layer * HDIM; bf16_t* AB = (bf16_t*)(opq(F.ws) + WS_AB);
    const int cg = tid & 127, h = cg >> 4;
    const f32x4 n0 = *(const f32x4*)(gain + 8 * cg), n1 = *(const f32x4*)(gain + 8 * cg + 4);
    for (int row0 = part * 4 + (tid >> 7); row0 < MROWS; row0 += nparts * 16) {
        f32x4 q0[4], q1[4]; u32x4 ow[4], gw[4];
#pragma unroll
        for (int u = 0; u < 4; ++u) { const int row = row0 + u * nparts * 4; if (row < MROWS) { const float* sq = SSQ + (size_t)row * 64 + h * 8;
            q0[u] = *(const f32x4*)sq; q1[u] = *(const f32x4*)(sq + 4); ow[u] = *(const u32x4*)(ORAW + (size_t)row * HDIM + 8 * cg); gw[u] = *(const u32x4*)(OG + (size_t)row * HDIM + 8 * cg); } }
#pragma unroll
        for (int u = 0; u < 4; ++u) { const int row = row0 + u * nparts * 4; if (row < MROWS) {
            const float ss = ((q0[u][0] + q0[u][1]) + (q0[u][2] + q0[u][3])) + ((q1[u][0] + q1[u][1]) + (q1[u][2] + q1[u][3]));
            const float rstd = __builtin_amdgcn_rsqf(ss * (1.0f / 128.0f) + EPS);
            const f32x4 o0 = {bf_lo(ow[u].x), bf_hi(ow[u].x), bf_lo(ow[u].y), bf_hi(ow[u].y)}, o1 = {bf_lo(ow[u].z), bf_hi(ow[u].z), bf_lo(ow[u].w), bf_hi(ow[u].w)};
            const f32x4 g0 = {bf_lo(gw[u].x), bf_hi(gw[u].x), bf_lo(gw[u].y), bf_hi(gw[u].y)}, g1 = {bf_lo(gw[u].z), bf_hi(gw[u].z), bf_lo(gw[u].w), bf_hi(gw[u].w)};
            st_bf16x8(AB + (size_t)row * DM + PD + 8 * cg, o0 * rstd * n0 * g0, o1 * rstd * n1 * g1); } }
    }
}
__device__ __forceinline__ void p_final(Frame& F) {
    PHASE_IDS();
    const bf16_t* HB = (const bf16_t*)(opq(F.ws) + WS_HB); const float* SS = (const float*)(opq(F.ws) + WS_SS); const float* nf = F.in[19];
    const int gw = F.vcu * NWAVES + wave, NGW = F.G * NWAVES;
    for (int m = gw; m < MROWS; m += NGW) {
        float s = 0.f;
#pragma unroll
        for (int j = 0; j < 8; ++j) s += SS[(size_t)j * MROWS + m];
        const float rstd = __builtin_amdgcn_rsqf(s * (1.0f / DM) + EPS);
        const u32x4* hr = (const u32x4*)(HB + (size_t)m * DM) + lane; f32x4* orow = (f32x4*)(F.out + (size_t)m * DM) + 2 * lane; const f32x4* g4 = (const f32x4*)nf + 2 * lane;
#pragma unroll
        for (int j = 0; j < 4; ++j) { const u32x4 w = hr[64 * j];
            orow[128 * j] = (f32x4){bf_lo(w.x), bf_hi(w.x), bf_lo(w.y), bf_hi(w.y)} * rstd * g4[128 * j];
            orow[128 * j + 1] = (f32x4){bf_lo(w.z), bf_hi(w.z), bf_lo(w.w), bf_hi(w.w)} * rstd * g4[128 * j + 1]; }
    }
}

constexpr int PH_PRO = 0, PH_KV = 1, PH_MQ = 2, PH_L0 = 3, PH_PER_LAYER = 10, PH_FINAL = PH_L0 + DEPTH * PH_PER_LAYER, N_PHASES = PH_FINAL + 1;
struct Args { const float* in[20]; float* out; unsigned char* ws; int lo, hi; };
__global__ void __launch_bounds__(NWAVES * 64, 2) mk_fwd(Args args) {
    extern __shared__ __attribute__((aligned(16))) unsigned char lds_raw[];
    Frame F;
    F.lds = (LAS unsigned char*)lds_raw;
    F.G = gridDim.x; { const int bx = blockIdx.x; F.vcu = (F.G % 8 == 0) ? (bx % 8) * (F.G / 8) + bx / 8 : bx; }
    F.in = args.in; F.out = args.out; F.ws = args.ws;
    unsigned char* ws = args.ws;
    for (int u = threadIdx.x; u < (LDS_BYTES - LDSCTL_OFF) / 4; u += NWAVES * 64) ((LAS unsigned*)(F.lds + LDSCTL_OFF))[u] = 0u;
    __syncthreads();
    const int lo = args.lo, hi = args.hi;
    unsigned* barw = (unsigned*)(ws + WS_CTL) + CW_BAR;
    XcdBarrier bar; bar.bar = barw; bar.x = 0; bar.st = (volatile LAS unsigned*)(F.lds + MISC_OFF) + 8;
    if (hi - lo > 1) bar = xcd_barrier_post(barw, (volatile LAS unsigned*)(F.lds + MISC_OFF) + 8);
#ifndef PHMASK
#define PHMASK 0xFFFFF
#endif
#define EN(j) (((PHMASK) >> (j)) & 1)
#define IN(k) (lo <= (k) && (k) < hi)
#define SEAM(k) do { if (IN(k) && IN((k) + 1)) xcd_barrier(bar); } while (0)
    const int G = F.G, c0 = (int)blockIdx.x;
    LAS unsigned char* ring = F.lds;

    if (EN(0) && IN(PH_PRO)) { p_prologue(F); } SEAM(PH_PRO);

    if (EN(1) && IN(PH_KV)) {
        pg8::Gemm g{(const bf16_t*)(ws + WS_MEMB), (const bf16_t*)(ws + WS_WK), DM, DM, DM}; pg8::Sched S; S.init_plain(MEMROWS / 256, 2 * DEPTH * DM / 256, G, c0, DM, DM);
        pg8::EpiRowScale E{(bf16_t*)(ws + WS_KVB), 2 * DEPTH * DM, nullptr, (const float*)(ws + WS_RSM), 1.0f};
        pg8::gemm_phase<pg8::EpiRowScale>(ring, g, S, E);
    } SEAM(PH_KV);

#define FOLD_MQ(ll, cc, GG) do { unsigned char* w_ = opq(ws); pg8::Gemm g{(const bf16_t*)(w_ + WS_KVB) + (size_t)(ll) * DM, (const bf16_t*)(w_ + WS_WL + (size_t)(ll) * WL_SIZE + WL_WXQ), 2 * DEPTH * DM, DM, XHD}; \
        pg8::Sched S; S.init(NB * XH, DM / 256, (GG), (cc), 0, 0, 0, 0, 0, 0); S.mode = 1; \
        pg8::EpiColScale E{(bf16_t*)(w_ + WS_MQ) + (size_t)(ll) * NB * XH * MEML * DM, DM, nullptr}; pg8::gemm_phase<pg8::EpiColScale>(ring, g, S, E); } while (0)
#define FOLD_VW(ll, cc, GG) do { unsigned char* w_ = opq(ws); pg8::Gemm g{(const bf16_t*)(w_ + WS_WL + (size_t)(ll) * WL_SIZE + WL_WXO), (const bf16_t*)(w_ + WS_KVB) + (size_t)DEPTH * DM + (size_t)(ll) * DM, DM, 2 * DEPTH * DM, XHD}; \
        pg8::Sched S; S.init(NB * DM / 256, XH, (GG), (cc), 0, 0, 0, 0, 0, 0); S.mode = 2; \
        pg8::EpiColScale E{(bf16_t*)(w_ + WS_VW) + (size_t)(ll) * NB * DM * XH * MEML, XH * MEML, nullptr}; pg8::gemm_phase<pg8::EpiColScale>(ring, g, S, E); } while (0)

    if (EN(2) && IN(PH_MQ)) {
        if (c0 < G / 2) FOLD_MQ(0, c0, G / 2); else FOLD_VW(0, c0 - G / 2, G - G / 2);
    } SEAM(PH_MQ);

    for (int l = 0; l < DEPTH; ++l) {
        const int pb = PH_L0 + l * PH_PER_LAYER;
        unsigned char* wl = opq(ws) + WS_WL + (size_t)l * WL_SIZE;
        if (EN(3) && IN(pb + 0)) {
            pg8::Gemm g{(const bf16_t*)(opq(ws) + WS_HB), (const bf16_t*)(wl + WL_WIN), DM, DM, DM}; pg8::Sched S; S.init_plain(MROWS / 256, INC / 256, G, c0, DM, DM);
            pg8::EpiZ E{(bf16_t*)(opq(ws) + WS_ZP), (bf16_t*)(opq(ws) + WS_Q), (bf16_t*)(opq(ws) + WS_KK), (bf16_t*)(opq(ws) + WS_V), (bf16_t*)(opq(ws) + WS_OG), (bf16_t*)(opq(ws) + WS_GA), (bf16_t*)(opq(ws) + WS_GB),
                        (float*)(opq(ws) + WS_G), (const float*)(opq(ws) + WS_SS), (const float*)(opq(ws) + WS_LB) + l * HDIM};
            S.i1 = 4;
            pg8::gemm_phase<pg8::EpiZ>(ring, g, S, E);
        } SEAM(pb + 0);
        if (EN(4) && IN(pb + 1)) { p_pool(F); p_hgrn_pre(F); } SEAM(pb + 1);
        if (EN(5) && IN(pb + 2)) { p_hgrn_scan(F); } SEAM(pb + 2);
        if (EN(6) && IN(pb + 3)) {
            if (c0 < G / 2) {
                pg8::Gemm g{(const bf16_t*)(opq(ws) + WS_POOLED), (const bf16_t*)(wl + WL_WG), PD, 256, 256}; pg8::Sched S;
                S.init(MROWS / 256, 4, G / 2, c0, (long)256 * PD * 2, 256 * 2, 0, 0, 0, (long)256 * 256 * 2);
                pg8::EpiColScale E{(bf16_t*)(opq(ws) + WS_AB), DM, F.in[4] + l * PD};
                pg8::gemm_phase<pg8::EpiColScale>(ring, g, S, E);
                {
                    pg8::Gemm g2{(const bf16_t*)(opq(ws) + WS_HB), (const bf16_t*)(wl + WL_WIN), DM, DM, DM}; pg8::Sched S2; S2.init_plain(MROWS / 256, INC / 256, G, c0, DM, DM); S2.i0 = 4;
                    pg8::EpiZ E2{(bf16_t*)(opq(ws) + WS_ZP), (bf16_t*)(opq(ws) + WS_Q), (bf16_t*)(opq(ws) + WS_KK), (bf16_t*)(opq(ws) + WS_V), (bf16_t*)(opq(ws) + WS_OG), (bf16_t*)(opq(ws) + WS_GA), (bf16_t*)(opq(ws) + WS_GB),
                                 (float*)(opq(ws) + WS_G), (const float*)(opq(ws) + WS_SS), (const float*)(opq(ws) + WS_LB) + l * HDIM};
                    pg8::gemm_phase<pg8::EpiZ>(ring, g2, S2, E2); }
            } else {
                p_hgrn_norm(F, l, c0 - G / 2, G - G / 2);
                if (l == 0) p_cvt_slot(F, 0, CV_L0_LATE_LO, CV_L0_LATE_HI - CV_L0_LATE_LO, c0 - G / 2, G - G / 2);
                if (l + 1 < DEPTH) p_cvt_slot(F, l + 1, 0, CV_N1, c0 - G / 2, G - G / 2); }
        } SEAM(pb + 3);
        if (EN(7) && IN(pb + 4)) {
            pg8::Gemm g{(const bf16_t*)(opq(ws) + WS_AB), (const bf16_t*)(wl + WL_WBR), DM, DM, DM}; pg8::Sched S; S.init_plain(MROWS / 256, DM / 256, G, c0, DM, DM);
            pg8::EpiBranch E{(bf16_t*)(opq(ws) + WS_MERGED), (const bf16_t*)(opq(ws) + WS_GA), (const bf16_t*)(opq(ws) + WS_GB)};
            pg8::gemm_phase<pg8::EpiBranch>(ring, g, S, E);
        } SEAM(pb + 4);
        if (EN(8) && IN(pb + 5)) {
            pg8::Gemm g{(const bf16_t*)(opq(ws) + WS_MERGED), (const bf16_t*)(wl + WL_WMIX), DM, DM, DM}; pg8::Sched S; S.init_plain(MROWS / 256, DM / 256, G, c0, DM, DM);
            pg8::EpiRes E{(bf16_t*)(opq(ws) + WS_HB), (float*)(opq(ws) + WS_SS)};
            pg8::gemm_phase<pg8::EpiRes, false>(ring, g, S, E);
        } SEAM(pb + 5);
        if (EN(9) && IN(pb + 6)) {
            pg8::Gemm g{(const bf16_t*)(opq(ws) + WS_HB), (const bf16_t*)(opq(ws) + WS_MQ) + (size_t)l * NB * XH * MEML * DM, DM, DM, DM}; pg8::Sched S;
            S.init(MROWS / 256, XH, G, c0, (long)256 * DM * 2, 0, 0, (long)XH * MEML * DM * 2, 3, (long)MEML * DM * 2);
            pg8::EpiSoftmax E{(bf16_t*)(opq(ws) + WS_P), XH * MEML, (const float*)(opq(ws) + WS_SS), 0.044194173824159216f};
            pg8::gemm_phase<pg8::EpiSoftmax, false>(ring, g, S, E);
            if (l + 1 < DEPTH && c0 >= G / 2) {
                FOLD_MQ(l + 1, c0 - G / 2, G - G / 2); FOLD_VW(l + 1, c0 - G / 2, G - G / 2);
                p_cvt_slot(F, l + 1, CV_N1, CV_N3, c0 - G / 2, G - G / 2); }
        } SEAM(pb + 6);
        if (EN(10) && IN(pb + 7)) {
            pg8::Gemm g{(const bf16_t*)(opq(ws) + WS_P), (const bf16_t*)(opq(ws) + WS_VW) + (size_t)l * NB * DM * XH * MEML, XH * MEML, XH * MEML, XH * MEML}; pg8::Sched S;
            S.init(MROWS / 256, DM / 256, G, c0, (long)256 * XH * MEML * 2, 0, 0, (long)DM * XH * MEML * 2, 3, (long)256 * XH * MEML * 2);
            pg8::EpiRes E{(bf16_t*)(opq(ws) + WS_HB), (float*)(opq(ws) + WS_SS)};
            pg8::gemm_phase<pg8::EpiRes, false>(ring, g, S, E);
        } SEAM(pb + 7);
        if (EN(11) && IN(pb + 8)) {
            pg8::Gemm g{(const bf16_t*)(opq(ws) + WS_HB), (const bf16_t*)(wl + WL_WFI), DM, DM, DM}; pg8::Sched S; S.init_plain(MROWS / 256, 2 * DFF / 256, G, c0, DM, DM);
            pg8::EpiFfn E{(bf16_t*)(opq(ws) + WS_ACT), (const float*)(opq(ws) + WS_SS)};
            pg8::gemm_phase<pg8::EpiFfn>(ring, g, S, E);
            if (l + 1 < DEPTH && c0 >= G / 2) p_cvt_slot(F, l + 1, CV_N1 + CV_N3, CV_N2, c0 - G / 2, G - G / 2);
        } SEAM(pb + 8);
        if (EN(12) && IN(pb + 9)) {
            pg8::Gemm g{(const bf16_t*)(opq(ws) + WS_ACT), (const bf16_t*)(wl + WL_WFO), DFF, DFF, DFF}; pg8::Sched S; S.init_plain(MROWS / 256, DM / 256, G, c0, DFF, DFF);
            pg8::EpiRes E{(bf16_t*)(opq(ws) + WS_HB), (float*)(opq(ws) + WS_SS)};
            pg8::gemm_phase<pg8::EpiRes, false>(ring, g, S, E);
        } SEAM(pb + 9);
    }
    if (EN(13) && IN(PH_FINAL)) { p_final(F); }
#ifdef PROBE_X
    if (IN(N_PHASES + 0)) { p_pool(F); }
    if (IN(N_PHASES + 1)) { p_hgrn_scan(F); }
    if (IN(N_PHASES + 3)) { p_hgrn_pre(F); }
    if (IN(N_PHASES + 4)) { if (c0 >= G / 2) p_cvt_slot(F, 1, 0, 8192, c0 - G / 2, G - G / 2); }
    if (IN(N_PHASES + 5)) { p_cvt_slot(F, 1, 0, 16384, c0, G); }
    if (IN(N_PHASES + 2)) {
        pg8::Gemm g{(const bf16_t*)(opq(ws) + WS_HB), (const bf16_t*)(opq(ws) + WS_WL + WL_WIN), DM, DM, DM}; pg8::Sched S; S.init_plain(MROWS / 256, INC / 256, G, c0, DM, DM);
        pg8::EpiColScale E{(bf16_t*)(opq(ws) + WS_ZP), INC, nullptr}; pg8::gemm_phase<pg8::EpiColScale>(ring, g, S, E); }
#endif
#undef FOLD_MQ
#undef FOLD_VW
#undef IN
#undef SEAM
}

extern "C" void kernel_launch(void* const* d_in, const int* in_sizes, int n_in, void* d_out, int out_size, void* d_ws, size_t ws_size, hipStream_t stream) {
    static int grid = 0;
    if (grid == 0) {
        if (n_in != 20 || out_size != MROWS * DM || ws_size < WS_END) { fprintf(stderr, "kernel_launch: unexpected problem (n_in %d, out %d, ws %zu < %zu)\n", n_in, out_size, ws_size, (size_t)WS_END); grid = -1; return; }
        if (hipFuncSetAttribute((const void*)mk_fwd, hipFuncAttributeMaxDynamicSharedMemorySize, LDS_BYTES) != hipSuccess) { fprintf(stderr, "kernel_launch: hipFuncSetAttribute failed\n"); grid = -1; return; }
        int per_cu = 0;
        if (hipOccupancyMaxActiveBlocksPerMultiprocessor(&per_cu, (const void*)mk_fwd, NWAVES * 64, LDS_BYTES) != hipSuccess || per_cu < 1) fprintf(stderr, "kernel_launch: occupancy query reports %d\n", per_cu);
        (void)hipGetLastError();
        grid = 256;
    }
    if (grid < 0) return;
    (void)hipMemsetAsync((char*)d_ws + WS_CTL, 0, CTL_ZERO_BYTES, stream);
    Args a{};
    for (int i = 0; i < 20; ++i) a.in[i] = (const float*)d_in[i];
    a.out = (float*)d_out; a.ws = (unsigned char*)d_ws;
#if MK_PER_PHASE
    for (int p = 0; p < N_PHASES; ++p) { a.lo = p; a.hi = p + 1; hipLaunchKernelGGL(mk_fwd, dim3(grid), dim3(NWAVES * 64), LDS_BYTES, stream, a); }
#else
    a.lo = 0; a.hi = N_PHASES; hipLaunchKernelGGL(mk_fwd, dim3(grid), dim3(NWAVES * 64), LDS_BYTES, stream, a);
#endif
#ifdef PROBE_X
    for (int l = 0; l < DEPTH; ++l) { const int p = (PROBE_X < 0) ? (-PROBE_X - 1) : (PROBE_X >= 200 ? PH_L0 + 3 * PH_PER_LAYER + PROBE_X - 200 : (PROBE_X >= 100 ? N_PHASES + PROBE_X - 100 : PH_L0 + l * PH_PER_LAYER + PROBE_X)); a.lo = p; a.hi = p + 1;
        hipLaunchKernelGGL(mk_fwd, dim3(grid), dim3(NWAVES * 64), LDS_BYTES, stream, a); }
#endif
}
```

Before: 4.949 ms.

## Drop precomputed decayed-K image in HGRN scan, transpose-read K from LDS

The HGRN precompute no longer writes a separate decayed-key image per chunk. It stores only Q and K images plus a per-chunk cross-decay vector, and the scan rebuilds the decayed key operand with ds_read_tr16 transposed LDS reads scaled by that vector. This shrinks the per-chunk image DMA and lets the scan triple-buffer chunks with hand-written global_load_lds. Pointer opacity is also reworked so addresses stay in the global address space instead of going through an SGPR-opaque base. In exchange the scan does more per-step arithmetic and LDS traffic, and uses inline asm that manipulates m0.

```diff
diff --git a/kernel.hip b/kernel.hip
--- a/kernel.hip
+++ b/kernel.hip
@@ -429,7 +429,7 @@
 constexpr size_t WS_MEMB = WS_VW + 64 * MiB;
 constexpr size_t WS_HIMG = WS_MEMB + 4 * MiB;
 constexpr size_t WS_HVEC = WS_HIMG + 52 * MiB;
-constexpr size_t WS_END = WS_HVEC + 1 * MiB;
+constexpr size_t WS_END = WS_HVEC + 2 * MiB;
 constexpr int CW_BAR = 4096;
 
 constexpr int RING_BYTES = 131072, LDS_BYTES = 163840, LDSCTL_OFF = LDS_BYTES - 1024, MISC_OFF = LDSCTL_OFF + 320;
@@ -503,7 +503,8 @@
 };
 #define LDS_WAIT() asm volatile("s_waitcnt lgkmcnt(0)" ::: "memory")
 __device__ __forceinline__ int opaque_tid() { int t = threadIdx.x; asm volatile("" : "+v"(t)); return t; }
-__device__ __forceinline__ unsigned char* opq(unsigned char* p) { asm volatile("" : "+s"(p)); return p; }
+template <class T> __device__ __forceinline__ T* g_(T* p) { return (T*)(GAS T*)p; }
+__device__ __forceinline__ size_t oq(size_t c) { asm volatile("" : "+s"(c)); return c; }
 #define PHASE_IDS() const int tid = opaque_tid(), lane = tid & 63, wave = __builtin_amdgcn_readfirstlane(tid >> 6); (void)lane; (void)wave
 __device__ __forceinline__ float wave_sum(float v) {
 #pragma unroll
@@ -520,18 +521,18 @@
 __device__ __forceinline__ void cvt_decode(const float* const* in, unsigned char* ws, int l, int r, CvtJob& j) {
     unsigned char* wl = ws + WS_WL + (size_t)l * WL_SIZE;
     j.gain = nullptr; j.dst_col = 0; j.src_ld = DM; j.dst_ld = DM; j.plain = 0;
-    if (r < IT_SQ) { const int kb = r / 32, nb = r % 32; j.W = in[13] + (size_t)l * DM * DM; j.gain = in[12] + l * DM; j.WT = (bf16_t*)(wl + WL_WXQ); j.k0 = 64 * kb; j.n0 = 64 * nb; j.dst_row = 0; j.plain = 1; return; } r -= IT_SQ;
-    if (r < IT_SQ) { const int kb = r / 32, nb = r % 32; j.W = in[15] + (size_t)l * DM * DM; j.WT = (bf16_t*)(wl + WL_WXO); j.k0 = 64 * kb; j.n0 = 64 * nb; j.dst_row = 64 * nb; return; } r -= IT_SQ;
-    if (r < IT_WIN) { const int kb = r / 144, nb = r % 144; j.W = in[2] + (size_t)l * DM * INC; j.src_ld = INC; j.gain = in[10] + l * DM; j.WT = (bf16_t*)(wl + WL_WIN); j.k0 = 64 * kb; j.n0 = 64 * nb; j.dst_row = 256 * pg8::zperm(nb >> 2) + 64 * (nb & 3); return; } r -= IT_WIN;
-    if (r < IT_WG) { const int g = r / 16, rr = r % 16, kb = rr / 4, nb = rr % 4; j.W = in[3] + (size_t)(l * 4 + g) * 256 * 256; j.src_ld = 256; j.WT = (bf16_t*)(wl + WL_WG); j.dst_ld = 256; j.k0 = 64 * kb; j.n0 = 64 * nb; j.dst_row = g * 256 + 64 * nb; return; } r -= IT_WG;
-    if (r < IT_BR) { const int kb = r / 32, nb = r % 32; j.W = in[7] + (size_t)l * PD * DM; j.WT = (bf16_t*)(wl + WL_WBR); j.k0 = 64 * kb; j.n0 = 64 * nb; j.dst_row = 64 * nb; return; } r -= IT_BR;
-    if (r < IT_BR) { const int kb = r / 32, nb = r % 32; j.W = in[8] + (size_t)l * HDIM * DM; j.WT = (bf16_t*)(wl + WL_WBR); j.k0 = 64 * kb; j.n0 = 64 * nb; j.dst_row = 64 * nb; j.dst_col = PD; return; } r -= IT_BR;
-    if (r < IT_SQ) { const int kb = r / 32, nb = r % 32; j.W = in[9] + (size_t)l * DM * DM; j.WT = (bf16_t*)(wl + WL_WMIX); j.k0 = 64 * kb; j.n0 = 64 * nb; j.dst_row = 64 * nb; return; } r -= IT_SQ;
-    if (r < IT_FI) { const int kb = r / 176, nb = r % 176, n0 = 64 * nb, s = n0 / DFF, jj = n0 % DFF; j.W = in[17] + (size_t)l * DM * 2 * DFF; j.src_ld = 2 * DFF; j.gain = in[16] + l * DM; j.WT = (bf16_t*)(wl + WL_WFI);
+    if (r < IT_SQ) { const int kb = r / 32, nb = r % 32; j.W = g_(in[13]) + (size_t)l * DM * DM; j.gain = g_(in[12]) + l * DM; j.WT = (bf16_t*)(wl + WL_WXQ); j.k0 = 64 * kb; j.n0 = 64 * nb; j.dst_row = 0; j.plain = 1; return; } r -= IT_SQ;
+    if (r < IT_SQ) { const int kb = r / 32, nb = r % 32; j.W = g_(in[15]) + (size_t)l * DM * DM; j.WT = (bf16_t*)(wl + WL_WXO); j.k0 = 64 * kb; j.n0 = 64 * nb; j.dst_row = 64 * nb; return; } r -= IT_SQ;
+    if (r < IT_WIN) { const int kb = r / 144, nb = r % 144; j.W = g_(in[2]) + (size_t)l * DM * INC; j.src_ld = INC; j.gain = g_(in[10]) + l * DM; j.WT = (bf16_t*)(wl + WL_WIN); j.k0 = 64 * kb; j.n0 = 64 * nb; j.dst_row = 256 * pg8::zperm(nb >> 2) + 64 * (nb & 3); return; } r -= IT_WIN;
+    if (r < IT_WG) { const int g = r / 16, rr = r % 16, kb = rr / 4, nb = rr % 4; j.W = g_(in[3]) + (size_t)(l * 4 + g) * 256 * 256; j.src_ld = 256; j.WT = (bf16_t*)(wl + WL_WG); j.dst_ld = 256; j.k0 = 64 * kb; j.n0 = 64 * nb; j.dst_row = g * 256 + 64 * nb; return; } r -= IT_WG;
+    if (r < IT_BR) { const int kb = r / 32, nb = r % 32; j.W = g_(in[7]) + (size_t)l * PD * DM; j.WT = (bf16_t*)(wl + WL_WBR); j.k0 = 64 * kb; j.n0 = 64 * nb; j.dst_row = 64 * nb; return; } r -= IT_BR;
+    if (r < IT_BR) { const int kb = r / 32, nb = r % 32; j.W = g_(in[8]) + (size_t)l * HDIM * DM; j.WT = (bf16_t*)(wl + WL_WBR); j.k0 = 64 * kb; j.n0 = 64 * nb; j.dst_row = 64 * nb; j.dst_col = PD; return; } r -= IT_BR;
+    if (r < IT_SQ) { const int kb = r / 32, nb = r % 32; j.W = g_(in[9]) + (size_t)l * DM * DM; j.WT = (bf16_t*)(wl + WL_WMIX); j.k0 = 64 * kb; j.n0 = 64 * nb; j.dst_row = 64 * nb; return; } r -= IT_SQ;
+    if (r < IT_FI) { const int kb = r / 176, nb = r % 176, n0 = 64 * nb, s = n0 / DFF, jj = n0 % DFF; j.W = g_(in[17]) + (size_t)l * DM * 2 * DFF; j.src_ld = 2 * DFF; j.gain = g_(in[16]) + l * DM; j.WT = (bf16_t*)(wl + WL_WFI);
         j.k0 = 64 * kb; j.n0 = n0; j.dst_row = 256 * (jj / 128) + 128 * s + (jj % 128); return; } r -= IT_FI;
-    if (r < IT_FO) { const int kb = r / 32, nb = r % 32; j.W = in[18] + (size_t)l * DFF * DM; j.WT = (bf16_t*)(wl + WL_WFO); j.dst_ld = DFF; j.k0 = 64 * kb; j.n0 = 64 * nb; j.dst_row = 64 * nb; return; } r -= IT_FO;
-    if (r < IT_SQ) { const int kb = r / 32, nb = r % 32; j.W = in[14] + (size_t)l * DM * 2 * DM; j.src_ld = 2 * DM; j.gain = in[11] + l * DM; j.WT = (bf16_t*)(ws + WS_WK); j.k0 = 64 * kb; j.n0 = 64 * nb; j.dst_row = (long)l * DM + 64 * nb; return; } r -= IT_SQ;
-    { const int kb = r / 32, nb = r % 32; j.W = in[14] + (size_t)l * DM * 2 * DM + DM; j.src_ld = 2 * DM; j.gain = in[11] + l * DM; j.WT = (bf16_t*)(ws + WS_WV); j.k0 = 64 * kb; j.n0 = 64 * nb; j.dst_row = (long)l * DM + 64 * nb; }
+    if (r < IT_FO) { const int kb = r / 32, nb = r % 32; j.W = g_(in[18]) + (size_t)l * DFF * DM; j.WT = (bf16_t*)(wl + WL_WFO); j.dst_ld = DFF; j.k0 = 64 * kb; j.n0 = 64 * nb; j.dst_row = 64 * nb; return; } r -= IT_FO;
+    if (r < IT_SQ) { const int kb = r / 32, nb = r % 32; j.W = g_(in[14]) + (size_t)l * DM * 2 * DM; j.src_ld = 2 * DM; j.gain = g_(in[11]) + l * DM; j.WT = (bf16_t*)(ws + WS_WK); j.k0 = 64 * kb; j.n0 = 64 * nb; j.dst_row = (long)l * DM + 64 * nb; return; } r -= IT_SQ;
+    { const int kb = r / 32, nb = r % 32; j.W = g_(in[14]) + (size_t)l * DM * 2 * DM + DM; j.src_ld = 2 * DM; j.gain = g_(in[11]) + l * DM; j.WT = (bf16_t*)(ws + WS_WV); j.k0 = 64 * kb; j.n0 = 64 * nb; j.dst_row = (long)l * DM + 64 * nb; }
 }
 __device__ __forceinline__ void cvt_load(const CvtJob& j, f32x4 (&v)[16], int lane) {
     const int kr = lane >> 4, n4 = lane & 15;
@@ -565,7 +566,7 @@
 __device__ __forceinline__ void p_cvt_slot(Frame& F, int l, int first, int count, int part, int nparts) {
     PHASE_IDS();
     LAS float* scr = (LAS float*)(F.lds + wave * 16384);
-    unsigned char* ws = opq(F.ws);
+    unsigned char* ws = F.ws;
     const int step = nparts * NWAVES;
     CvtJob ja, jb; f32x4 va[16], vb[16];
     int r = part * NWAVES + wave;
@@ -588,9 +589,9 @@
     PHASE_IDS();
     LAS float* scr = (LAS float*)(F.lds + wave * 16384);
     const int gw = F.vcu * NWAVES + wave, NGW = F.G * NWAVES;
-    unsigned char* ws = F.ws;
+    unsigned char* ws = g_(F.ws);
     for (int c = blockIdx.x * 512 + tid; c < HDIM; c += F.G * 512) {
-        const float* hl = F.in[5]; float v[4], mx = -3.0e38f;
+        const float* hl = g_(F.in[5]); float v[4], mx = -3.0e38f;
 #pragma unroll
         for (int l = 0; l < 4; ++l) { v[l] = hl[l * HDIM + c]; mx = fmaxf(mx, v[l]); }
         float s = 0.f;
@@ -602,14 +603,14 @@
         for (int l = 1; l < 4; ++l) { cs += v[l] * inv; LB[l * HDIM + c] = cs; }
     }
     {
-        const float* x = F.in[0]; bf16_t* HB = (bf16_t*)(ws + WS_HB); float* SS = (float*)(ws + WS_SS);
+        const float* x = g_(F.in[0]); bf16_t* HB = (bf16_t*)(ws + WS_HB); float* SS = (float*)(ws + WS_SS);
         for (int m = gw; m < MROWS; m += NGW) {
             const f32x4* xr = (const f32x4*)(x + (size_t)m * DM) + lane; u32x2* br = (u32x2*)(HB + (size_t)m * DM) + lane;
 #pragma unroll
             for (int j = 0; j < 8; ++j) { const f32x4 v = xr[64 * j]; u32x2 w; w.x = cvt_pk_bf16(v[0], v[1]); w.y = cvt_pk_bf16(v[2], v[3]); br[64 * j] = w;
                 const float s = wave_sum((v[0] * v[0] + v[1] * v[1]) + (v[2] * v[2] + v[3] * v[3])); if (lane == 0) SS[(size_t)j * MROWS + m] = s; }
         }
-        const float* mem = F.in[1]; bf16_t* MB = (bf16_t*)(ws + WS_MEMB); float* RSM = (float*)(ws + WS_RSM);
+        const float* mem = g_(F.in[1]); bf16_t* MB = (bf16_t*)(ws + WS_MEMB); float* RSM = (float*)(ws + WS_RSM);
         for (int m = gw; m < MEMROWS; m += NGW) {
             const f32x4* xr = (const f32x4*)(mem + (size_t)m * DM) + lane; u32x2* br = (u32x2*)(MB + (size_t)m * DM) + lane; float s = 0.f;
 #pragma unroll
@@ -630,7 +631,7 @@
 
 __device__ __forceinline__ void p_pool(Frame& F) {
     PHASE_IDS();
-    const bf16_t* ZP = (const bf16_t*)(opq(F.ws) + WS_ZP); bf16_t* PO = (bf16_t*)(opq(F.ws) + WS_POOLED);
+    const bf16_t* ZP = (const bf16_t*)(F.ws + oq(WS_ZP)); bf16_t* PO = (bf16_t*)(F.ws + oq(WS_POOLED));
     for (int id = F.vcu * 512 + tid; id < (MROWS / 8) * 128; id += F.G * 512) {
         const int cg = id & 127, run = id >> 7, r0 = run * 8, t0 = r0 & (SEQ - 1), w = 2 << (cg >> 5);
         f32x4 s0 = {0.f, 0.f, 0.f, 0.f}, s1 = {0.f, 0.f, 0.f, 0.f};
@@ -646,9 +647,10 @@
 typedef float hg_f32x2 __attribute__((ext_vector_type(2)));
 template <int CTRL> __device__ __forceinline__ float dpp_t(float v) { return __builtin_bit_cast(float, __builtin_amdgcn_mov_dpp(__builtin_bit_cast(int, v), CTRL, 0xf, 0xf, true)); }
 #define dpp_f(v, ctrl) dpp_t<ctrl>(v)
-constexpr int HG_IMG_BYTES = 53248, HG_IQP = 0, HG_IKP = 17408, HG_IKD = 34816;
+constexpr int HG_IMG_BYTES = 34816, HG_IQP = 0, HG_IKP = 17408, HG_IMG_LDS = 36864;
+constexpr int HG_VEC = 384;
 constexpr int HG_TOT = 0;
-constexpr int HS_IMG = 0, HS_VT = 2 * HG_IMG_BYTES, HS_PS = HS_VT + 3 * 2304, HS_ST = HS_PS + 2 * 9216, HS_OI = HS_ST + 3 * 4352, HS_END = HS_OI + 2 * 4096;
+constexpr int HS_IMG = 0, HS_VT = 3 * HG_IMG_LDS, HS_PS = HS_VT + 3 * 2304, HS_ST = HS_PS + 2 * 9216, HS_OI = HS_ST + 3 * 4352, HS_END = HS_OI + 2 * 4096;
 static_assert(HS_END <= LDSCTL_OFF, "hgrn scan LDS map");
 #define HG_BAR() do { asm volatile("s_waitcnt lgkmcnt(0)" ::: "memory"); __builtin_amdgcn_s_barrier(); asm volatile("" ::: "memory"); } while (0)
 __device__ __forceinline__ void hgp_load(const float* G, const bf16_t* Q, const bf16_t* KK, int unit, int wave, int lane, hg_f32x2 (&g)[8], unsigned (&q2)[8], unsigned (&k2)[8]) {
@@ -667,27 +669,22 @@
     hg_f32x2 offs = {0.f, 0.f}, bmid = {0.f, 0.f}, bl = {0.f, 0.f};
 #pragma unroll
     for (int s = 0; s < 8; ++s) { const hg_f32x2 ts = *(const LAS hg_f32x2*)(T + (s * 128 + 2 * lane) * 4); if (s < wave) offs += ts; if (s < 4) bmid += ts; bl += ts; }
-    const float cd0 = ex2(bl.x - bmid.x), cd1 = ex2(bl.y - bmid.y);
     unsigned char* img = IMG + (size_t)unit * HG_IMG_BYTES;
-    float kd0[8], kd1[8];
 #pragma unroll
     for (int i = 0; i < 8; ++i) { const int t = 8 * wave + i; const hg_f32x2 x = offs + p[i] - bmid;
         const float qa = bf_lo(q2[i]), qb = bf_hi(q2[i]), ka = bf_lo(k2[i]), kb = bf_hi(k2[i]);
         const float ep0 = ex2(fminf(x.x, 126.f)), ep1 = ex2(fminf(x.y, 126.f)), ek0 = ex2(fminf(-x.x, 126.f)), ek1 = ex2(fminf(-x.y, 126.f));
-        kd0[i] = ka * ek0 * cd0; kd1[i] = kb * ek1 * cd1;
         *(unsigned*)(img + HG_IQP + t * 272 + lane * 4) = cvt_pk_bf16(qa * ep0, qb * ep1);
         *(unsigned*)(img + HG_IKP + t * 272 + lane * 4) = cvt_pk_bf16(ka * ek0, kb * ek1); }
-    u32x4 w0, w1;
-    w0.x = cvt_pk_bf16(kd0[0], kd0[1]); w0.y = cvt_pk_bf16(kd0[2], kd0[3]); w0.z = cvt_pk_bf16(kd0[4], kd0[5]); w0.w = cvt_pk_bf16(kd0[6], kd0[7]);
-    w1.x = cvt_pk_bf16(kd1[0], kd1[1]); w1.y = cvt_pk_bf16(kd1[2], kd1[3]); w1.z = cvt_pk_bf16(kd1[4], kd1[5]); w1.w = cvt_pk_bf16(kd1[6], kd1[7]);
-    *(u32x4*)(img + HG_IKD + (2 * lane) * 144 + wave * 16) = w0; *(u32x4*)(img + HG_IKD + (2 * lane + 1) * 144 + wave * 16) = w1;
-    if (wave == 0) { hg_f32x2 d; d.x = ex2(bl.x); d.y = ex2(bl.y); *(hg_f32x2*)(VEC + (size_t)unit * 256 + 2 * lane) = d;
-                     hg_f32x2 ci; ci.x = ex2(bmid.x); ci.y = ex2(bmid.y); *(hg_f32x2*)(VEC + (size_t)unit * 256 + 128 + 2 * lane) = ci; }
+    if (wave == 0) { float* v = VEC + (size_t)unit * HG_VEC + 2 * lane;
+        hg_f32x2 d; d.x = ex2(bl.x); d.y = ex2(bl.y); *(hg_f32x2*)v = d;
+        hg_f32x2 ci; ci.x = ex2(bmid.x); ci.y = ex2(bmid.y); *(hg_f32x2*)(v + 128) = ci;
+        hg_f32x2 cd; cd.x = ex2(bl.x - bmid.x); cd.y = ex2(bl.y - bmid.y); *(hg_f32x2*)(v + 256) = cd; }
 }
 __device__ __forceinline__ void p_hgrn_pre(Frame& F) {
     PHASE_IDS();
-    const bf16_t* Q = (const bf16_t*)(opq(F.ws) + WS_Q); const bf16_t* KK = (const bf16_t*)(opq(F.ws) + WS_KK); const float* G = (const float*)(opq(F.ws) + WS_G);
-    unsigned char* IMG = opq(F.ws) + WS_HIMG; float* VEC = (float*)(opq(F.ws) + WS_HVEC);
+    const bf16_t* Q = (const bf16_t*)(F.ws + oq(WS_Q)); const bf16_t* KK = (const bf16_t*)(F.ws + oq(WS_KK)); const float* G = (const float*)(F.ws + oq(WS_G));
+    unsigned char* IMG = F.ws + oq(WS_HIMG); float* VEC = (float*)(F.ws + oq(WS_HVEC));
     hg_f32x2 ga[8], gb[8]; unsigned qa[8], qb[8], ka[8], kb[8];
     int u = blockIdx.x;
     if (u < 1024) hgp_load(G, Q, KK, u, wave, lane, ga, qa, ka);
@@ -703,32 +700,44 @@
     }
     HG_BAR();
 }
-struct HgCtx { const bf16_t* V; const unsigned char* IMG; const float* VEC; bf16_t* ORAW; float* SSQ; LAS unsigned char* L; int tid, lane, wave, lr, lq, b, h, vs, ubase; };
+struct HgCtx { const bf16_t* V; const unsigned char* IMG; const float* VEC; bf16_t* ORAW; float* SSQ; LAS unsigned char* L; int tid, lane, wave, lr, lq, b, h, vs, ubase; unsigned voff; };
 __device__ __forceinline__ void hgs_dma(const HgCtx& X, int c, int buf) {
-    const unsigned char* src = X.IMG + (size_t)(X.ubase + c) * HG_IMG_BYTES + X.lane * 16;
-#pragma nounroll
-    for (int i = 0; i < 13; ++i) { const int j = X.wave + 4 * i;
-        __builtin_amdgcn_global_load_lds((const unsigned*)(src + j * 1024), (LAS unsigned*)(X.L + HS_IMG + buf * HG_IMG_BYTES + j * 1024), 16, 0, 0); }
-}
-__device__ __forceinline__ unsigned hgs_vload(const HgCtx& X, int c) {
-    const int cc = c < SEQ / 64 ? c : SEQ / 64 - 1;
-    return *(const unsigned*)(X.V + ((size_t)X.b * SEQ + (size_t)cc * 64 + (X.tid >> 3)) * HDIM + X.h * 128 + X.vs * 16 + 2 * (X.tid & 7));
+    const char* src = (const char*)X.IMG + (size_t)(X.ubase + c) * HG_IMG_BYTES + (size_t)X.wave * 1024 + X.voff;
+    const unsigned dst = (unsigned)__builtin_amdgcn_readfirstlane((int)(unsigned)(size_t)(X.L + HS_IMG + buf * HG_IMG_LDS + X.wave * 1024));
+#pragma unroll
+    for (int i = 0; i < 9; ++i) { unsigned keep; const char* g = src + i * 4096; const unsigned d = dst + (unsigned)i * 4096u;
+        asm volatile("s_mov_b32 %0, m0\n\ts_mov_b32 m0, %2\n\ts_nop 0\n\tglobal_load_lds_dwordx4 %1, off\n\ts_mov_b32 m0, %0" : "=&s"(keep) : "v"(g), "s"(d) : "memory"); }
+}
+__device__ __forceinline__ unsigned hgs_vload(const HgCtx& X, int c, int k) {
+    const int cc = c < SEQ / 64 ? c : SEQ / 64 - 1, idx = (X.tid & 255) + 256 * k;
+    return *(const unsigned*)(X.V + ((size_t)X.b * SEQ + (size_t)cc * 64 + (idx >> 3)) * HDIM + X.h * 128 + X.vs * 16 + 2 * (idx & 7));
 }
 __device__ __forceinline__ f32x4 hgs_vec(const HgCtx& X, int c, int tile, int which) {
     const int cc = c < SEQ / 64 ? c : SEQ / 64 - 1;
-    return *(const f32x4*)(X.VEC + (size_t)(X.ubase + cc) * 256 + which * 128 + 16 * tile + 4 * X.lq);
-}
+    return *(const f32x4*)(X.VEC + (size_t)(X.ubase + cc) * HG_VEC + which * 128 + 16 * tile + 4 * X.lq);
+}
+typedef short hg_s16x4 __attribute__((ext_vector_type(4)));
+__device__ __forceinline__ bf16x8 hgs_kpt(LAS unsigned char* KP, int j, int ks, int lane) {
+    const int g = lane >> 4, q = (lane & 15) >> 2, p = lane & 3;
+    LAS unsigned char* a0 = KP + (32 * ks + 8 * g + q) * 272 + (16 * j + 4 * p) * 2;
+    const hg_s16x4 lo = __builtin_amdgcn_ds_read_tr16_b64_v4i16((LAS hg_s16x4*)a0), hi = __builtin_amdgcn_ds_read_tr16_b64_v4i16((LAS hg_s16x4*)(a0 + 4 * 272));
+    bf16x8 r; r[0] = lo[0]; r[1] = lo[1]; r[2] = lo[2]; r[3] = lo[3]; r[4] = hi[0]; r[5] = hi[1]; r[6] = hi[2]; r[7] = hi[3]; return r;
+}
+struct HgSet { unsigned v2a, v2b; f32x4 dd0, dd1, ci0, ci1, cd0, cd1; };
 template <int K3>
-__device__ __forceinline__ void hgs_step(const HgCtx& X, int c, unsigned& v2r, f32x4& dd0r, f32x4& dd1r, f32x4& ci0r, f32x4& ci1r, f32x4& st0, f32x4& st1) {
-    LAS unsigned char* L = X.L; const int wave = X.wave, lr = X.lr, lq = X.lq, tid = X.tid;
+__device__ __forceinline__ void hgs_step(const HgCtx& X, int c, HgSet& R, f32x4& st0, f32x4& st1) {
+    LAS unsigned char* L = X.L; const int wave = X.wave, lr = X.lr, lq = X.lq, tid = X.tid, lane = X.lane;
     const int par = c & 1; const bool main_on = c < SEQ / 64;
-    LAS unsigned char* IM = L + HS_IMG + par * HG_IMG_BYTES; LAS unsigned char* VT = L + HS_VT + K3 * 2304;
-    if (wave < 4) asm volatile("s_waitcnt vmcnt(0)" ::: "memory");
-    if (main_on) { const unsigned v2 = v2r; const int s = tid >> 3, vp = tid & 7; *(LAS bf16_t*)(VT + (2 * vp) * 144 + s * 2) = (bf16_t)(v2 & 0xffffu); *(LAS bf16_t*)(VT + (2 * vp + 1) * 144 + s * 2) = (bf16_t)(v2 >> 16); }
+    LAS unsigned char* IM = L + HS_IMG + K3 * HG_IMG_LDS; LAS unsigned char* VT = L + HS_VT + K3 * 2304;
+    if (wave < 4) {
+        if (c + 1 < SEQ / 64) asm volatile("s_waitcnt vmcnt(9)" ::: "memory"); else asm volatile("s_waitcnt vmcnt(0)" ::: "memory");
+    } else if (main_on) {
+#pragma unroll
+        for (int k = 0; k < 2; ++k) { const unsigned v2 = k ? R.v2b : R.v2a; const int idx = (tid & 255) + 256 * k, s = idx >> 3, vp = idx & 7;
+            *(LAS bf16_t*)(VT + (2 * vp) * 144 + s * 2) = (bf16_t)(v2 & 0xffffu); *(LAS bf16_t*)(VT + (2 * vp + 1) * 144 + s * 2) = (bf16_t)(v2 >> 16); } }
     HG_BAR();
-    const unsigned v2n = hgs_vload(X, c + 3);
     if (wave < 4) {
-        if (c + 1 < SEQ / 64) hgs_dma(X, c + 1, par ^ 1);
+        if (c + 2 < SEQ / 64) hgs_dma(X, c + 2, (K3 + 2) % 3);
         if (main_on) {
             LAS unsigned char* PS = L + HS_PS + par * 9216;
 #pragma unroll
@@ -750,7 +759,7 @@
         }
     } else {
         const int wq = wave - 4;
-        f32x4 dd0n = dd0r, dd1n = dd1r, ci0n = ci0r, ci1n = ci1r;
+        HgSet N = R; N.v2a = hgs_vload(X, c + 3, 0); N.v2b = hgs_vload(X, c + 3, 1);
         if (main_on) {
             { f32x4 a2 = {0.f, 0.f, 0.f, 0.f}; LAS unsigned char* ST = L + HS_ST + K3 * 4352;
 #pragma unroll
@@ -759,16 +768,17 @@
               LAS float* OI = (LAS float*)(L + HS_OI + par * 4096);
 #pragma unroll
               for (int r = 0; r < 4; ++r) OI[(16 * wq + 4 * lq + r) * 16 + lr] = a2[r]; }
-            { const f32x4 dd0 = dd0r, dd1 = dd1r, ci0 = ci0r, ci1 = ci1r; LAS unsigned char* STn = L + HS_ST + ((K3 + 1) % 3) * 4352;
-              st0 = st0 * dd0; st1 = st1 * dd1;
+            { LAS unsigned char* STn = L + HS_ST + ((K3 + 1) % 3) * 4352; f32x4 t0 = {0.f, 0.f, 0.f, 0.f}, t1 = t0;
 #pragma unroll
               for (int ks = 0; ks < 2; ++ks) { const bf16x8 B = *(const LAS bf16x8*)(VT + lr * 144 + (32 * ks + 8 * lq) * 2);
-                  const bf16x8 A0 = *(const LAS bf16x8*)(IM + HG_IKD + (16 * wq + lr) * 144 + (32 * ks + 8 * lq) * 2), A1 = *(const LAS bf16x8*)(IM + HG_IKD + (16 * (wq + 4) + lr) * 144 + (32 * ks + 8 * lq) * 2);
-                  st0 = __builtin_amdgcn_mfma_f32_16x16x32_bf16(A0, B, st0, 0, 0, 0); st1 = __builtin_amdgcn_mfma_f32_16x16x32_bf16(A1, B, st1, 0, 0, 0); }
-              const f32x4 s0 = st0 * ci0, s1 = st1 * ci1;
+                  const bf16x8 A0 = hgs_kpt(IM + HG_IKP, wq, ks, lane), A1 = hgs_kpt(IM + HG_IKP, wq + 4, ks, lane);
+                  t0 = __builtin_amdgcn_mfma_f32_16x16x32_bf16(A0, B, t0, 0, 0, 0); t1 = __builtin_amdgcn_mfma_f32_16x16x32_bf16(A1, B, t1, 0, 0, 0); }
+              st0 = st0 * R.dd0 + t0 * R.cd0; st1 = st1 * R.dd1 + t1 * R.cd1;
+              const f32x4 s0 = st0 * R.ci0, s1 = st1 * R.ci1;
               u32x2 w; w.x = cvt_pk_bf16(s0[0], s0[1]); w.y = cvt_pk_bf16(s0[2], s0[3]); *(LAS u32x2*)(STn + lr * 272 + (16 * wq + 4 * lq) * 2) = w;
               w.x = cvt_pk_bf16(s1[0], s1[1]); w.y = cvt_pk_bf16(s1[2], s1[3]); *(LAS u32x2*)(STn + lr * 272 + (16 * (wq + 4) + 4 * lq) * 2) = w; }
-            dd0n = hgs_vec(X, c + 3, wq, 0); dd1n = hgs_vec(X, c + 3, wq + 4, 0); ci0n = hgs_vec(X, c + 4, wq, 1); ci1n = hgs_vec(X, c + 4, wq + 4, 1);
+            N.dd0 = hgs_vec(X, c + 3, wq, 0); N.dd1 = hgs_vec(X, c + 3, wq + 4, 0); N.ci0 = hgs_vec(X, c + 4, wq, 1); N.ci1 = hgs_vec(X, c + 4, wq + 4, 1);
+            N.cd0 = hgs_vec(X, c + 3, wq, 2); N.cd1 = hgs_vec(X, c + 3, wq + 4, 2);
         }
         if (c >= 1) {
             LAS unsigned char* PSp = L + HS_PS + (par ^ 1) * 9216; LAS unsigned char* VTp = L + HS_VT + ((K3 + 2) % 3) * 2304; const LAS float* OIp = (const LAS float*)(L + HS_OI + (par ^ 1) * 4096);
@@ -783,29 +793,30 @@
                 ss += dpp_f(ss, 0xB1); ss += dpp_f(ss, 0x4E); ss += dpp_f(ss, 0x141); ss += dpp_f(ss, 0x140);
                 if (lr == 0) X.SSQ[row * 64 + X.h * 8 + X.vs] = ss; }
         }
-        dd0r = dd0n; dd1r = dd1n; ci0r = ci0n; ci1r = ci1n;
-    }
-    v2r = v2n;
+        R = N;
+    }
+}
+__device__ __forceinline__ void hgs_set(const HgCtx& X, int c, int wq, HgSet& R) {
+    R.dd0 = hgs_vec(X, c, wq, 0); R.dd1 = hgs_vec(X, c, wq + 4, 0); R.ci0 = hgs_vec(X, c + 1, wq, 1); R.ci1 = hgs_vec(X, c + 1, wq + 4, 1); R.cd0 = hgs_vec(X, c, wq, 2); R.cd1 = hgs_vec(X, c, wq + 4, 2);
 }
 __device__ __forceinline__ void p_hgrn_scan(Frame& F) {
     PHASE_IDS();
-    HgCtx X; X.V = (const bf16_t*)(opq(F.ws) + WS_V); X.IMG = opq(F.ws) + WS_HIMG; X.VEC = (const float*)(opq(F.ws) + WS_HVEC);
-    X.ORAW = (bf16_t*)(opq(F.ws) + WS_ORAW); X.SSQ = (float*)(opq(F.ws) + WS_SSQ); X.L = F.lds; X.tid = tid; X.lane = lane; X.wave = wave; X.lr = lane & 15; X.lq = lane >> 4;
+    HgCtx X; X.V = (const bf16_t*)(F.ws + oq(WS_V)); X.IMG = F.ws + oq(WS_HIMG); X.VEC = (const float*)(F.ws + oq(WS_HVEC));
+    X.ORAW = (bf16_t*)(F.ws + oq(WS_ORAW)); X.SSQ = (float*)(F.ws + oq(WS_SSQ)); X.L = F.lds; X.tid = tid; X.lane = lane; X.wave = wave; X.lr = lane & 15; X.lq = lane >> 4; X.voff = (unsigned)lane * 16u;
     for (int unit = F.vcu; unit < 256; unit += F.G) {
         X.vs = unit & 7; X.h = (unit >> 3) & 7; X.b = unit >> 6; X.ubase = (X.b * 8 + X.h) * 32;
         for (int i = tid; i < 4352 / 4; i += 512) ((LAS unsigned*)(X.L + HS_ST))[i] = 0u;
         for (int i = tid; i < 2 * 9216 / 4; i += 512) ((LAS unsigned*)(X.L + HS_PS))[i] = 0u;
-        if (wave < 4) hgs_dma(X, 0, 0);
         f32x4 st0 = {0.f, 0.f, 0.f, 0.f}, st1 = st0;
         const int wq = wave & 3;
-        unsigned va = hgs_vload(X, 0), vb = hgs_vload(X, 1), vc = hgs_vload(X, 2);
-        f32x4 d0a = hgs_vec(X, 0, wq, 0), d1a = hgs_vec(X, 0, wq + 4, 0), c0a = hgs_vec(X, 1, wq, 1), c1a = hgs_vec(X, 1, wq + 4, 1);
-        f32x4 d0b = hgs_vec(X, 1, wq, 0), d1b = hgs_vec(X, 1, wq + 4, 0), c0b = hgs_vec(X, 2, wq, 1), c1b = hgs_vec(X, 2, wq + 4, 1);
-        f32x4 d0c = hgs_vec(X, 2, wq, 0), d1c = hgs_vec(X, 2, wq + 4, 0), c0c = hgs_vec(X, 3, wq, 1), c1c = hgs_vec(X, 3, wq + 4, 1);
+        HgSet Ra, Rb, Rc;
+        if (wave < 4) { hgs_dma(X, 0, 0); hgs_dma(X, 1, 1); }
+        else { Ra.v2a = hgs_vload(X, 0, 0); Ra.v2b = hgs_vload(X, 0, 1); Rb.v2a = hgs_vload(X, 1, 0); Rb.v2b = hgs_vload(X, 1, 1); Rc.v2a = hgs_vload(X, 2, 0); Rc.v2b = hgs_vload(X, 2, 1);
+               hgs_set(X, 0, wq, Ra); hgs_set(X, 1, wq, Rb); hgs_set(X, 2, wq, Rc); }
         for (int c = 0; c < SEQ / 64 + 1; c += 3) {
-            hgs_step<0>(X, c, va, d0a, d1a, c0a, c1a, st0, st1);
-            hgs_step<1>(X, c + 1, vb, d0b, d1b, c0b, c1b, st0, st1);
-            hgs_step<2>(X, c + 2, vc, d0c, d1c, c0c, c1c, st0, st1);
+            hgs_step<0>(X, c, Ra, st0, st1);
+            hgs_step<1>(X, c + 1, Rb, st0, st1);
+            hgs_step<2>(X, c + 2, Rc, st0, st1);
         }
         HG_BAR();
     }
@@ -813,8 +824,8 @@
 #undef HG_BAR
 __device__ __forceinline__ void p_hgrn_norm(Frame& F, int layer, int part, int nparts) {
     PHASE_IDS();
-    const bf16_t* ORAW = (const bf16_t*)(opq(F.ws) + WS_ORAW); const bf16_t* OG = (const bf16_t*)(opq(F.ws) + WS_OG); const float* SSQ = (const float*)(opq(F.ws) + WS_SSQ);
-    const float* gain = F.in[6] + layer * HDIM; bf16_t* AB = (bf16_t*)(opq(F.ws) + WS_AB);
+    const bf16_t* ORAW = (const bf16_t*)(F.ws + oq(WS_ORAW)); const bf16_t* OG = (const bf16_t*)(F.ws + oq(WS_OG)); const float* SSQ = (const float*)(F.ws + oq(WS_SSQ));
+    const float* gain = g_(F.in[6]) + layer * HDIM; bf16_t* AB = (bf16_t*)(F.ws + oq(WS_AB));
     const int cg = tid & 127, h = cg >> 4;
     const f32x4 n0 = *(const f32x4*)(gain + 8 * cg), n1 = *(const f32x4*)(gain + 8 * cg + 4);
     for (int row0 = part * 4 + (tid >> 7); row0 < MROWS; row0 += nparts * 16) {
@@ -833,14 +844,14 @@
 }
 __device__ __forceinline__ void p_final(Frame& F) {
     PHASE_IDS();
-    const bf16_t* HB = (const bf16_t*)(opq(F.ws) + WS_HB); const float* SS = (const float*)(opq(F.ws) + WS_SS); const float* nf = F.in[19];
+    const bf16_t* HB = (const bf16_t*)(F.ws + oq(WS_HB)); const float* SS = (const float*)(F.ws + oq(WS_SS)); const float* nf = g_(F.in[19]);
     const int gw = F.vcu * NWAVES + wave, NGW = F.G * NWAVES;
     for (int m = gw; m < MROWS; m += NGW) {
         float s = 0.f;
 #pragma unroll
         for (int j = 0; j < 8; ++j) s += SS[(size_t)j * MROWS + m];
         const float rstd = __builtin_amdgcn_rsqf(s * (1.0f / DM) + EPS);
-        const u32x4* hr = (const u32x4*)(HB + (size_t)m * DM) + lane; f32x4* orow = (f32x4*)(F.out + (size_t)m * DM) + 2 * lane; const f32x4* g4 = (const f32x4*)nf + 2 * lane;
+        const u32x4* hr = (const u32x4*)(HB + (size_t)m * DM) + lane; f32x4* orow = (f32x4*)(g_(F.out) + (size_t)m * DM) + 2 * lane; const f32x4* g4 = (const f32x4*)nf + 2 * lane;
 #pragma unroll
         for (int j = 0; j < 4; ++j) { const u32x4 w = hr[64 * j];
             orow[128 * j] = (f32x4){bf_lo(w.x), bf_hi(w.x), bf_lo(w.y), bf_hi(w.y)} * rstd * g4[128 * j];
@@ -856,7 +867,7 @@
     F.lds = (LAS unsigned char*)lds_raw;
     F.G = gridDim.x; { const int bx = blockIdx.x; F.vcu = (F.G % 8 == 0) ? (bx % 8) * (F.G / 8) + bx / 8 : bx; }
     F.in = args.in; F.out = args.out; F.ws = args.ws;
-    unsigned char* ws = args.ws;
+    unsigned char* ws = g_(args.ws);
     for (int u = threadIdx.x; u < (LDS_BYTES - LDSCTL_OFF) / 4; u += NWAVES * 64) ((LAS unsigned*)(F.lds + LDSCTL_OFF))[u] = 0u;
     __syncthreads();
     const int lo = args.lo, hi = args.hi;
@@ -880,10 +891,10 @@
         pg8::gemm_phase<pg8::EpiRowScale>(ring, g, S, E);
     } SEAM(PH_KV);
 
-#define FOLD_MQ(ll, cc, GG) do { unsigned char* w_ = opq(ws); pg8::Gemm g{(const bf16_t*)(w_ + WS_KVB) + (size_t)(ll) * DM, (const bf16_t*)(w_ + WS_WL + (size_t)(ll) * WL_SIZE + WL_WXQ), 2 * DEPTH * DM, DM, XHD}; \
+#define FOLD_MQ(ll, cc, GG) do { unsigned char* w_ = ws + oq(0); pg8::Gemm g{(const bf16_t*)(w_ + WS_KVB) + (size_t)(ll) * DM, (const bf16_t*)(w_ + WS_WL + (size_t)(ll) * WL_SIZE + WL_WXQ), 2 * DEPTH * DM, DM, XHD}; \
         pg8::Sched S; S.init(NB * XH, DM / 256, (GG), (cc), 0, 0, 0, 0, 0, 0); S.mode = 1; \
         pg8::EpiColScale E{(bf16_t*)(w_ + WS_MQ) + (size_t)(ll) * NB * XH * MEML * DM, DM, nullptr}; pg8::gemm_phase<pg8::EpiColScale>(ring, g, S, E); } while (0)
-#define FOLD_VW(ll, cc, GG) do { unsigned char* w_ = opq(ws); pg8::Gemm g{(const bf16_t*)(w_ + WS_WL + (size_t)(ll) * WL_SIZE + WL_WXO), (const bf16_t*)(w_ + WS_KVB) + (size_t)DEPTH * DM + (size_t)(ll) * DM, DM, 2 * DEPTH * DM, XHD}; \
+#define FOLD_VW(ll, cc, GG) do { unsigned char* w_ = ws + oq(0); pg8::Gemm g{(const bf16_t*)(w_ + WS_WL + (size_t)(ll) * WL_SIZE + WL_WXO), (const bf16_t*)(w_ + WS_KVB) + (size_t)DEPTH * DM + (size_t)(ll) * DM, DM, 2 * DEPTH * DM, XHD}; \
         pg8::Sched S; S.init(NB * DM / 256, XH, (GG), (cc), 0, 0, 0, 0, 0, 0); S.mode = 2; \
         pg8::EpiColScale E{(bf16_t*)(w_ + WS_VW) + (size_t)(ll) * NB * DM * XH * MEML, XH * MEML, nullptr}; pg8::gemm_phase<pg8::EpiColScale>(ring, g, S, E); } while (0)
 
@@ -893,11 +904,11 @@
 
     for (int l = 0; l < DEPTH; ++l) {
         const int pb = PH_L0 + l * PH_PER_LAYER;
-        unsigned char* wl = opq(ws) + WS_WL + (size_t)l * WL_SIZE;
+        unsigned char* wl = ws + oq(WS_WL) + (size_t)l * WL_SIZE;
         if (EN(3) && IN(pb + 0)) {
-            pg8::Gemm g{(const bf16_t*)(opq(ws) + WS_HB), (const bf16_t*)(wl + WL_WIN), DM, DM, DM}; pg8::Sched S; S.init_plain(MROWS / 256, INC / 256, G, c0, DM, DM);
-            pg8::EpiZ E{(bf16_t*)(opq(ws) + WS_ZP), (bf16_t*)(opq(ws) + WS_Q), (bf16_t*)(opq(ws) + WS_KK), (bf16_t*)(opq(ws) + WS_V), (bf16_t*)(opq(ws) + WS_OG), (bf16_t*)(opq(ws) + WS_GA), (bf16_t*)(opq(ws) + WS_GB),
-                        (float*)(opq(ws) + WS_G), (const float*)(opq(ws) + WS_SS), (const float*)(opq(ws) + WS_LB) + l * HDIM};
+            pg8::Gemm g{(const bf16_t*)(ws + oq(WS_HB)), (const bf16_t*)(wl + WL_WIN), DM, DM, DM}; pg8::Sched S; S.init_plain(MROWS / 256, INC / 256, G, c0, DM, DM);
+            pg8::EpiZ E{(bf16_t*)(ws + oq(WS_ZP)), (bf16_t*)(ws + oq(WS_Q)), (bf16_t*)(ws + oq(WS_KK)), (bf16_t*)(ws + oq(WS_V)), (bf16_t*)(ws + oq(WS_OG)), (bf16_t*)(ws + oq(WS_GA)), (bf16_t*)(ws + oq(WS_GB)),
+                        (float*)(ws + oq(WS_G)), (const float*)(ws + oq(WS_SS)), (const float*)(ws + oq(WS_LB)) + l * HDIM};
             S.i1 = 4;
             pg8::gemm_phase<pg8::EpiZ>(ring, g, S, E);
         } SEAM(pb + 0);
@@ -905,14 +916,14 @@
         if (EN(5) && IN(pb + 2)) { p_hgrn_scan(F); } SEAM(pb + 2);
         if (EN(6) && IN(pb + 3)) {
             if (c0 < G / 2) {
-                pg8::Gemm g{(const bf16_t*)(opq(ws) + WS_POOLED), (const bf16_t*)(wl + WL_WG), PD, 256, 256}; pg8::Sched S;
+                pg8::Gemm g{(const bf16_t*)(ws + oq(WS_POOLED)), (const bf16_t*)(wl + WL_WG), PD, 256, 256}; pg8::Sched S;
                 S.init(MROWS / 256, 4, G / 2, c0, (long)256 * PD * 2, 256 * 2, 0, 0, 0, (long)256 * 256 * 2);
-                pg8::EpiColScale E{(bf16_t*)(opq(ws) + WS_AB), DM, F.in[4] + l * PD};
+                pg8::EpiColScale E{(bf16_t*)(ws + oq(WS_AB)), DM, g_(F.in[4]) + l * PD};
                 pg8::gemm_phase<pg8::EpiColScale>(ring, g, S, E);
                 {
-                    pg8::Gemm g2{(const bf16_t*)(opq(ws) + WS_HB), (const bf16_t*)(wl + WL_WIN), DM, DM, DM}; pg8::Sched S2; S2.init_plain(MROWS / 256, INC / 256, G, c0, DM, DM); S2.i0 = 4;
-                    pg8::EpiZ E2{(bf16_t*)(opq(ws) + WS_ZP), (bf16_t*)(opq(ws) + WS_Q), (bf16_t*)(opq(ws) + WS_KK), (bf16_t*)(opq(ws) + WS_V), (bf16_t*)(opq(ws) + WS_OG), (bf16_t*)(opq(ws) + WS_GA), (bf16_t*)(opq(ws) + WS_GB),
-                                 (float*)(opq(ws) + WS_G), (const float*)(opq(ws) + WS_SS), (const float*)(opq(ws) + WS_LB) + l * HDIM};
+                    pg8::Gemm g2{(const bf16_t*)(ws + oq(WS_HB)), (const bf16_t*)(wl + WL_WIN), DM, DM, DM}; pg8::Sched S2; S2.init_plain(MROWS / 256, INC / 256, G, c0, DM, DM); S2.i0 = 4;
+                    pg8::EpiZ E2{(bf16_t*)(ws + oq(WS_ZP)), (bf16_t*)(ws + oq(WS_Q)), (bf16_t*)(ws + oq(WS_KK)), (bf16_t*)(ws + oq(WS_V)), (bf16_t*)(ws + oq(WS_OG)), (bf16_t*)(ws + oq(WS_GA)), (bf16_t*)(ws + oq(WS_GB)),
+                                 (float*)(ws + oq(WS_G)), (const float*)(ws + oq(WS_SS)), (const float*)(ws + oq(WS_LB)) + l * HDIM};
                     pg8::gemm_phase<pg8::EpiZ>(ring, g2, S2, E2); }
             } else {
                 p_hgrn_norm(F, l, c0 - G / 2, G - G / 2);
@@ -920,39 +931,39 @@
                 if (l + 1 < DEPTH) p_cvt_slot(F, l + 1, 0, CV_N1, c0 - G / 2, G - G / 2); }
         } SEAM(pb + 3);
         if (EN(7) && IN(pb + 4)) {
-            pg8::Gemm g{(const bf16_t*)(opq(ws) + WS_AB), (const bf16_t*)(wl + WL_WBR), DM, DM, DM}; pg8::Sched S; S.init_plain(MROWS / 256, DM / 256, G, c0, DM, DM);
-            pg8::EpiBranch E{(bf16_t*)(opq(ws) + WS_MERGED), (const bf16_t*)(opq(ws) + WS_GA), (const bf16_t*)(opq(ws) + WS_GB)};
+            pg8::Gemm g{(const bf16_t*)(ws + oq(WS_AB)), (const bf16_t*)(wl + WL_WBR), DM, DM, DM}; pg8::Sched S; S.init_plain(MROWS / 256, DM / 256, G, c0, DM, DM);
+            pg8::EpiBranch E{(bf16_t*)(ws + oq(WS_MERGED)), (const bf16_t*)(ws + oq(WS_GA)), (const bf16_t*)(ws + oq(WS_GB))};
             pg8::gemm_phase<pg8::EpiBranch>(ring, g, S, E);
         } SEAM(pb + 4);
         if (EN(8) && IN(pb + 5)) {
-            pg8::Gemm g{(const bf16_t*)(opq(ws) + WS_MERGED), (const bf16_t*)(wl + WL_WMIX), DM, DM, DM}; pg8::Sched S; S.init_plain(MROWS / 256, DM / 256, G, c0, DM, DM);
-            pg8::EpiRes E{(bf16_t*)(opq(ws) + WS_HB), (float*)(opq(ws) + WS_SS)};
+            pg8::Gemm g{(const bf16_t*)(ws + oq(WS_MERGED)), (const bf16_t*)(wl + WL_WMIX), DM, DM, DM}; pg8::Sched S; S.init_plain(MROWS / 256, DM / 256, G, c0, DM, DM);
+            pg8::EpiRes E{(bf16_t*)(ws + oq(WS_HB)), (float*)(ws + oq(WS_SS))};
             pg8::gemm_phase<pg8::EpiRes, false>(ring, g, S, E);
         } SEAM(pb + 5);
         if (EN(9) && IN(pb + 6)) {
-            pg8::Gemm g{(const bf16_t*)(opq(ws) + WS_HB), (const bf16_t*)(opq(ws) + WS_MQ) + (size_t)l * NB * XH * MEML * DM, DM, DM, DM}; pg8::Sched S;
+            pg8::Gemm g{(const bf16_t*)(ws + oq(WS_HB)), (const bf16_t*)(ws + oq(WS_MQ)) + (size_t)l * NB * XH * MEML * DM, DM, DM, DM}; pg8::Sched S;
             S.init(MROWS / 256, XH, G, c0, (long)256 * DM * 2, 0, 0, (long)XH * MEML * DM * 2, 3, (long)MEML * DM * 2);
-            pg8::EpiSoftmax E{(bf16_t*)(opq(ws) + WS_P), XH * MEML, (const float*)(opq(ws) + WS_SS), 0.044194173824159216f};
+            pg8::EpiSoftmax E{(bf16_t*)(ws + oq(WS_P)), XH * MEML, (const float*)(ws + oq(WS_SS)), 0.044194173824159216f};
             pg8::gemm_phase<pg8::EpiSoftmax, false>(ring, g, S, E);
             if (l + 1 < DEPTH && c0 >= G / 2) {
                 FOLD_MQ(l + 1, c0 - G / 2, G - G / 2); FOLD_VW(l + 1, c0 - G / 2, G - G / 2);
                 p_cvt_slot(F, l + 1, CV_N1, CV_N3, c0 - G / 2, G - G / 2); }
         } SEAM(pb + 6);
         if (EN(10) && IN(pb + 7)) {
-            pg8::Gemm g{(const bf16_t*)(opq(ws) + WS_P), (const bf16_t*)(opq(ws) + WS_VW) + (size_t)l * NB * DM * XH * MEML, XH * MEML, XH * MEML, XH * MEML}; pg8::Sched S;
+            pg8::Gemm g{(const bf16_t*)(ws + oq(WS_P)), (const bf16_t*)(ws + oq(WS_VW)) + (size_t)l * NB * DM * XH * MEML, XH * MEML, XH * MEML, XH * MEML}; pg8::Sched S;
             S.init(MROWS / 256, DM / 256, G, c0, (long)256 * XH * MEML * 2, 0, 0, (long)DM * XH * MEML * 2, 3, (long)256 * XH * MEML * 2);
-            pg8::EpiRes E{(bf16_t*)(opq(ws) + WS_HB), (float*)(opq(ws) + WS_SS)};
+            pg8::EpiRes E{(bf16_t*)(ws + oq(WS_HB)), (float*)(ws + oq(WS_SS))};
             pg8::gemm_phase<pg8::EpiRes, false>(ring, g, S, E);
         } SEAM(pb + 7);
         if (EN(11) && IN(pb + 8)) {
-            pg8::Gemm g{(const bf16_t*)(opq(ws) + WS_HB), (const bf16_t*)(wl + WL_WFI), DM, DM, DM}; pg8::Sched S; S.init_plain(MROWS / 256, 2 * DFF / 256, G, c0, DM, DM);
-            pg8::EpiFfn E{(bf16_t*)(opq(ws) + WS_ACT), (const float*)(opq(ws) + WS_SS)};
+            pg8::Gemm g{(const bf16_t*)(ws + oq(WS_HB)), (const bf16_t*)(wl + WL_WFI), DM, DM, DM}; pg8::Sched S; S.init_plain(MROWS / 256, 2 * DFF / 256, G, c0, DM, DM);
+            pg8::EpiFfn E{(bf16_t*)(ws + oq(WS_ACT)), (const float*)(ws + oq(WS_SS))};
             pg8::gemm_phase<pg8::EpiFfn>(ring, g, S, E);
             if (l + 1 < DEPTH && c0 >= G / 2) p_cvt_slot(F, l + 1, CV_N1 + CV_N3, CV_N2, c0 - G / 2, G - G / 2);
         } SEAM(pb + 8);
         if (EN(12) && IN(pb + 9)) {
-            pg8::Gemm g{(const bf16_t*)(opq(ws) + WS_ACT), (const bf16_t*)(wl + WL_WFO), DFF, DFF, DFF}; pg8::Sched S; S.init_plain(MROWS / 256, DM / 256, G, c0, DFF, DFF);
-            pg8::EpiRes E{(bf16_t*)(opq(ws) + WS_HB), (float*)(opq(ws) + WS_SS)};
+            pg8::Gemm g{(const bf16_t*)(ws + oq(WS_ACT)), (const bf16_t*)(wl + WL_WFO), DFF, DFF, DFF}; pg8::Sched S; S.init_plain(MROWS / 256, DM / 256, G, c0, DFF, DFF);
+            pg8::EpiRes E{(bf16_t*)(ws + oq(WS_HB)), (float*)(ws + oq(WS_SS))};
             pg8::gemm_phase<pg8::EpiRes, false>(ring, g, S, E);
         } SEAM(pb + 9);
     }
@@ -964,8 +975,8 @@
     if (IN(N_PHASES + 4)) { if (c0 >= G / 2) p_cvt_slot(F, 1, 0, 8192, c0 - G / 2, G - G / 2); }
     if (IN(N_PHASES + 5)) { p_cvt_slot(F, 1, 0, 16384, c0, G); }
     if (IN(N_PHASES + 2)) {
-        pg8::Gemm g{(const bf16_t*)(opq(ws) + WS_HB), (const bf16_t*)(opq(ws) + WS_WL + WL_WIN), DM, DM, DM}; pg8::Sched S; S.init_plain(MROWS / 256, INC / 256, G, c0, DM, DM);
-        pg8::EpiColScale E{(bf16_t*)(opq(ws) + WS_ZP), INC, nullptr}; pg8::gemm_phase<pg8::EpiColScale>(ring, g, S, E); }
+        pg8::Gemm g{(const bf16_t*)(ws + oq(WS_HB)), (const bf16_t*)(ws + oq(WS_WL) + WL_WIN), DM, DM, DM}; pg8::Sched S; S.init_plain(MROWS / 256, INC / 256, G, c0, DM, DM);
+        pg8::EpiColScale E{(bf16_t*)(ws + oq(WS_ZP)), INC, nullptr}; pg8::gemm_phase<pg8::EpiColScale>(ring, g, S, E); }
 #endif
 #undef FOLD_MQ
 #undef FOLD_VW
```

Result: faster. 4.841 ms (-2.2%).
